# Performance work log

Measured on AMD Instinct MI355X. Metric: run time of the kernel, lower is better.

The kernel has to match this reference:

```python
"""One inference step (DEPTH=2 layers) of a hybrid causal decoder trunk, run for a prompt group and a sample group that share the same parameters.

Layer (sandwich norm, parallel gated branches):
  h = RMSNorm(x)
  one combined input projection h @ w_in -> [GDN q|k|v|z|beta|alpha, dilated-attn q|k|v (3 groups x 4 heads), pool channels, 3 merge gates]
  A: gated DeltaNet (causal short conv width 4 + SiLU on q/k/v, L2-normed q/k, per-head decay, chunked delta rule, gated RMSNorm output)
  B: dilated sliding-window attention, groups (128,1),(512,4),(2048,16), keys gathered by stride, NoPE; group outputs combined per head slot weighted by their softmax denominators
  C: multi-scale trailing mean pooling (windows 2/4/8/16 on 4 channel groups) minus the token, per-group linear map, per-channel scale
  merged = sum_i sigmoid(gate_i) * (branch_i @ w_br_i);  x = x + RMSNorm(merged @ w_out)
  x = x + RMSNorm(SwiGLU(RMSNorm(x)))

Inputs:
  x_prompt (BATCH, SEQ, D_MODEL); x_sample (DEC_BATCH, DEC_SEQ, D_MODEL)
  cache_win1 (DEPTH, DEC_BATCH, min(128, PAST_LEN), 2, H_G, HD_B)   k/v rows (index 0 = k, 1 = v) of group (128,1)
  cache_win2 (DEPTH, DEC_BATCH, min(512, PAST_LEN), 2, H_G, HD_B)   group (512,4)
  cache_win3 (DEPTH, DEC_BATCH, min(2048, PAST_LEN), 2, H_G, HD_B)  group (2048,16)
  state_gdn  (DEPTH, DEC_BATCH, H_A, DK_A, DV_A)   gated-delta matrix state
  state_conv (DEPTH, DEC_BATCH, CONV_K-1, CONV_CH)  last pre-conv q/k/v rows
  state_pool (DEPTH, DEC_BATCH, POOL_HIST, C_POOL)  last pool-input rows
  weights, each with a leading DEPTH axis.
Returns the tuple
  (y_prompt (BATCH, SEQ, D_MODEL), y_sample (DEC_BATCH, DEC_SEQ, D_MODEL),
   win1_prompt (DEPTH, BATCH, min(128, SEQ), 2, H_G, HD_B), win2_prompt (.., min(512, SEQ), ..), win3_prompt (.., min(2048, SEQ), ..),
   gdn_prompt (DEPTH, BATCH, H_A, DK_A, DV_A), conv_prompt (DEPTH, BATCH, CONV_K-1, CONV_CH), pool_prompt (DEPTH, BATCH, POOL_HIST, C_POOL),
   win1_sample (DEPTH, DEC_BATCH, min(128, PAST_LEN+DEC_SEQ), 2, H_G, HD_B), win2_sample, win3_sample,
   gdn_sample (DEPTH, DEC_BATCH, H_A, DK_A, DV_A), conv_sample (DEPTH, DEC_BATCH, CONV_K-1, CONV_CH), pool_sample (DEPTH, DEC_BATCH, POOL_HIST, C_POOL))
"""
import jax, jax.numpy as jnp
from jax import lax
import numpy as np

D_MODEL = 2048
BATCH = 4
SEQ = 2048
DEPTH = 2
DEC_BATCH = 32
DEC_SEQ = 4
PAST_LEN = 8192

H_A = 8
DK_A = 128
DV_A = 128
QK_A = H_A * DK_A
V_A = H_A * DV_A
CONV_K = 4
CONV_CH = 2 * QK_A + V_A
GDN_CHUNK = 64
DIL_GROUPS = ((128, 1), (512, 4), (2048, 16))
N_GROUPS = len(DIL_GROUPS)
H_G = 4
HD_B = 128
QKV_B = N_GROUPS * H_G * HD_B
OUT_B = H_G * HD_B
Q_BLOCK = 128
POOL_WINDOWS = (2, 4, 8, 16)
C_POOL = 1024
CG = C_POOL // len(POOL_WINDOWS)
POOL_HIST = max(POOL_WINDOWS) - 1
D_FF = ((8 * D_MODEL + 3 * 256 - 1) // (3 * 256)) * 256
EPS = 1e-6
L2_EPS = 1e-6
IN_SPLITS = (QK_A, QK_A, V_A, V_A, H_A, H_A, QKV_B, QKV_B, QKV_B, C_POOL, D_MODEL, D_MODEL, D_MODEL)
N_IN = sum(IN_SPLITS)


def _rms_norm(x, gain):
    xf = x.astype(jnp.float32)
    y = xf * lax.rsqrt(jnp.mean(xf * xf, axis=-1, keepdims=True) + EPS)
    return (y * gain.astype(jnp.float32)).astype(x.dtype)


def _split(x, sizes):
    cuts = [int(c) for c in np.cumsum(sizes)[:-1]]
    return jnp.split(x, cuts, axis=-1)


def _l2norm(x):
    return x * lax.rsqrt(jnp.sum(x * x, axis=-1, keepdims=True) + L2_EPS)


def _causal_conv(hist, u, w):
    T = u.shape[1]
    xp = jnp.concatenate([hist.astype(u.dtype), u], axis=1)
    out = xp[:, 0:T] * w[0]
    for j in range(1, CONV_K):
        out = out + xp[:, j:j + T] * w[j]
    return out, xp[:, -(CONV_K - 1):]


def _gdn_chunked(q, k, v, g, beta, s0, chunk):
    Bn, T, H, DK = q.shape
    DV = v.shape[-1]
    N = T // chunk

    def blocks(t):
        return t.reshape(Bn, N, chunk, H, t.shape[-1]).transpose(1, 0, 3, 2, 4)

    qc, kc, vc = blocks(q), blocks(k), blocks(v)
    gc = jnp.cumsum(g.reshape(Bn, N, chunk, H).transpose(1, 0, 3, 2), axis=-1)
    bc = beta.reshape(Bn, N, chunk, H).transpose(1, 0, 3, 2)
    incl = jnp.tril(jnp.ones((chunk, chunk), dtype=bool))
    strict = jnp.tril(jnp.ones((chunk, chunk), dtype=bool), k=-1)
    diff = gc[..., :, None] - gc[..., None, :]
    decay = jnp.where(incl, jnp.exp(jnp.where(incl, diff, 0.0)), 0.0)
    kb = kc * bc[..., None]
    lower = jnp.where(strict, jnp.einsum('nbhid,nbhjd->nbhij', kb, kc) * decay, 0.0)
    eye = jnp.eye(chunk, dtype=jnp.float32)
    tinv = lax.linalg.triangular_solve(eye + lower, jnp.broadcast_to(eye, lower.shape), left_side=True, lower=True)
    u = tinv @ (vc * bc[..., None])
    w = tinv @ (kb * jnp.exp(gc)[..., None])
    a_intra = jnp.where(incl, jnp.einsum('nbhid,nbhjd->nbhij', qc, kc) * decay, 0.0)

    def step(s, xs):
        qi, ki, ui, wi, gi, ai = xs
        v_new = ui - wi @ s
        o = (qi * jnp.exp(gi)[..., None]) @ s + ai @ v_new
        g_last = gi[..., -1]
        s = s * jnp.exp(g_last)[..., None, None] + jnp.einsum('bhcd,bhce->bhde', ki * jnp.exp(g_last[..., None] - gi)[..., None], v_new)
        return s, o

    s_final, o = lax.scan(step, s0, (qc, kc, u, w, gc, a_intra))
    o = o.transpose(1, 0, 3, 2, 4).reshape(Bn, T, H, DV)
    return o, s_final


def _dilated_group(q, k, v, q_idx, dil, n_back):
    dist = jnp.arange(n_back + 1) * dil
    idx = q_idx[:, None] - dist[None, :]
    valid = idx >= 0
    idx = jnp.maximum(idx, 0)
    kg = k[:, idx].astype(jnp.float32)
    vg = v[:, idx].astype(jnp.float32)
    s = jnp.einsum('bqhd,bqjhd->bqhj', q.astype(jnp.float32), kg) * (HD_B ** -0.5)
    s = jnp.where(valid[None, :, None, :], s, -jnp.inf)
    m = jnp.max(s, axis=-1)
    p = jnp.exp(s - m[..., None])
    return jnp.einsum('bqhj,bqjhd->bqhd', p, vg), m, jnp.sum(p, axis=-1)


def _dilated_mixture(qs, ks, vs, q_idxs):
    parts = [_dilated_group(q, k, v, qi, dil, win // dil)
             for q, k, v, qi, (win, dil) in zip(qs, ks, vs, q_idxs, DIL_GROUPS)]
    m_all = jnp.stack([pt[1] for pt in parts])
    e = jnp.exp(m_all - jnp.max(m_all, axis=0))
    num = sum(e[i][..., None] * parts[i][0] for i in range(N_GROUPS))
    den = sum(e[i] * parts[i][2] for i in range(N_GROUPS))
    return num / den[..., None]


def _dilated_prompt(q, k, v):
    Bn, S = q.shape[:2]
    nb = S // Q_BLOCK
    qb = q.reshape(Bn, nb, Q_BLOCK, N_GROUPS, H_G, HD_B).transpose(1, 0, 2, 3, 4, 5)
    k_g = [k[:, :, gi] for gi in range(N_GROUPS)]
    v_g = [v[:, :, gi] for gi in range(N_GROUPS)]

    def blk(args):
        i, qi = args
        q_idx = i * Q_BLOCK + jnp.arange(Q_BLOCK)
        return _dilated_mixture([qi[:, :, gi] for gi in range(N_GROUPS)], k_g, v_g, [q_idx] * N_GROUPS)

    o = lax.map(blk, (jnp.arange(nb), qb))
    return o.transpose(1, 0, 2, 3, 4).reshape(Bn, S, H_G, HD_B)


def _multiscale_pool(hist, u, pos):
    T = u.shape[1]
    xp = jnp.concatenate([hist.astype(u.dtype), u], axis=1)
    xf = xp.astype(jnp.float32)
    csum = jnp.concatenate([jnp.zeros_like(xf[:, :1]), jnp.cumsum(xf, axis=1)], axis=1)
    end = csum[:, POOL_HIST + 1:POOL_HIST + 1 + T]
    means = []
    for gi, win in enumerate(POOL_WINDOWS):
        ch = slice(gi * CG, (gi + 1) * CG)
        start = csum[:, POOL_HIST + 1 - win:POOL_HIST + 1 - win + T, ch]
        cnt = jnp.minimum(win, pos + 1).astype(jnp.float32)[None, :, None]
        means.append((end[..., ch] - start) / cnt)
    mixed = jnp.concatenate(means, axis=-1) - xf[:, POOL_HIST:]
    return mixed.astype(u.dtype), xp[:, -POOL_HIST:]


def _layer(x, lp, hist, prompt):
    (w_in, conv_w, a_log, dt_bias, gdn_gain, w_pool, pool_scale,
     w_br_a, w_br_b, w_br_c, w_out, w_gu, w_down,
     g_pre_mix, g_post_mix, g_pre_ffn, g_post_ffn) = lp
    conv_hist, s0, pool_hist, win_hists = hist
    Bn, T, _ = x.shape
    dt = x.dtype
    h = _rms_norm(x, g_pre_mix)
    (qa, ka, va, za, ba, aa, qb, kb, vb, uc, ga, gb, gc) = _split(h @ w_in, IN_SPLITS)

    qkv, conv_new = _causal_conv(conv_hist, jnp.concatenate([qa, ka, va], axis=-1), conv_w)
    qkv = jax.nn.silu(qkv).astype(jnp.float32)
    q, k, v = _split(qkv, (QK_A, QK_A, V_A))
    q = _l2norm(q.reshape(Bn, T, H_A, DK_A)) * (DK_A ** -0.5)
    k = _l2norm(k.reshape(Bn, T, H_A, DK_A))
    v = v.reshape(Bn, T, H_A, DV_A)
    beta = jax.nn.sigmoid(ba.astype(jnp.float32))
    g = -jnp.exp(a_log.astype(jnp.float32)) * jax.nn.softplus(aa.astype(jnp.float32) + dt_bias.astype(jnp.float32))
    chunk = GDN_CHUNK if prompt else T
    o, s_new = _gdn_chunked(q, k, v, g, beta, s0.astype(jnp.float32), chunk)
    o = o * lax.rsqrt(jnp.mean(o * o, axis=-1, keepdims=True) + EPS) * gdn_gain.astype(jnp.float32)
    o = o * jax.nn.silu(za.astype(jnp.float32).reshape(Bn, T, H_A, DV_A))
    out_a = o.reshape(Bn, T, V_A).astype(dt)

    qb = qb.reshape(Bn, T, N_GROUPS, H_G, HD_B)
    kb = kb.reshape(Bn, T, N_GROUPS, H_G, HD_B)
    vb = vb.reshape(Bn, T, N_GROUPS, H_G, HD_B)
    kv_new = [jnp.stack([kb[:, :, gi], vb[:, :, gi]], axis=2) for gi in range(N_GROUPS)]
    if prompt:
        ob = _dilated_prompt(qb, kb, vb)
        kv_all = kv_new
    else:
        kv_all = [jnp.concatenate([win_hists[gi].astype(dt), kv_new[gi]], axis=1) for gi in range(N_GROUPS)]
        q_idxs = [kv.shape[1] - T + jnp.arange(T) for kv in kv_all]
        ob = _dilated_mixture([qb[:, :, gi] for gi in range(N_GROUPS)],
                              [kv[:, :, 0] for kv in kv_all], [kv[:, :, 1] for kv in kv_all], q_idxs)
    win_new = [kv_all[gi][:, -win:] for gi, (win, _) in enumerate(DIL_GROUPS)]
    out_b = ob.reshape(Bn, T, OUT_B).astype(dt)

    pos = jnp.arange(T) + (0 if prompt else PAST_LEN)
    pooled, pool_new = _multiscale_pool(pool_hist, uc, pos)
    oc = jnp.einsum('btgc,gcd->btgd', pooled.reshape(Bn, T, len(POOL_WINDOWS), CG), w_pool).reshape(Bn, T, C_POOL) * pool_scale

    merged = (jax.nn.sigmoid(ga) * (out_a @ w_br_a)
              + jax.nn.sigmoid(gb) * (out_b @ w_br_b)
              + jax.nn.sigmoid(gc) * (oc @ w_br_c))
    x = x + _rms_norm(merged @ w_out, g_post_mix)

    gate, up = _split(_rms_norm(x, g_pre_ffn) @ w_gu, (D_FF, D_FF))
    x = x + _rms_norm((jax.nn.silu(gate) * up) @ w_down, g_post_ffn)
    return x, (win_new[0], win_new[1], win_new[2], s_new.astype(dt), conv_new, pool_new)


def setup_inputs(seed: int = 0) -> dict:
    key = jax.random.key(seed)
    ks = jax.random.split(key, 32)
    f32 = jnp.float32

    def nrm(k, shape, s=1.0):
        return jax.random.normal(k, shape, f32) * s

    wb = [min(win, PAST_LEN) for win, _ in DIL_GROUPS]
    return {
        'x_prompt': nrm(ks[0], (BATCH, SEQ, D_MODEL)),
        'x_sample': nrm(ks[1], (DEC_BATCH, DEC_SEQ, D_MODEL)),
        'cache_win1': nrm(ks[2], (DEPTH, DEC_BATCH, wb[0], 2, H_G, HD_B)),
        'cache_win2': nrm(ks[3], (DEPTH, DEC_BATCH, wb[1], 2, H_G, HD_B)),
        'cache_win3': nrm(ks[4], (DEPTH, DEC_BATCH, wb[2], 2, H_G, HD_B)),
        'state_gdn': nrm(ks[5], (DEPTH, DEC_BATCH, H_A, DK_A, DV_A), 0.1),
        'state_conv': nrm(ks[6], (DEPTH, DEC_BATCH, CONV_K - 1, CONV_CH)),
        'state_pool': nrm(ks[7], (DEPTH, DEC_BATCH, POOL_HIST, C_POOL)),
        'w_in': nrm(ks[8], (DEPTH, D_MODEL, N_IN), D_MODEL ** -0.5),
        'conv_w': nrm(ks[9], (DEPTH, CONV_K, CONV_CH), CONV_K ** -0.5),
        'a_log': jnp.log(jax.random.uniform(ks[10], (DEPTH, H_A), f32, 1.0, 16.0)),
        'dt_bias': jnp.log(jnp.expm1(jax.random.uniform(ks[11], (DEPTH, H_A), f32, 1e-3, 0.1))),
        'gdn_gain': 1.0 + nrm(ks[12], (DEPTH, DV_A), 0.02),
        'w_pool': nrm(ks[13], (DEPTH, len(POOL_WINDOWS), CG, CG), CG ** -0.5),
        'pool_scale': 1.0 + nrm(ks[14], (DEPTH, C_POOL), 0.02),
        'w_br_a': nrm(ks[15], (DEPTH, V_A, D_MODEL), V_A ** -0.5),
        'w_br_b': nrm(ks[16], (DEPTH, OUT_B, D_MODEL), OUT_B ** -0.5),
        'w_br_c': nrm(ks[17], (DEPTH, C_POOL, D_MODEL), C_POOL ** -0.5),
        'w_out': nrm(ks[18], (DEPTH, D_MODEL, D_MODEL), D_MODEL ** -0.5),
        'w_gu': nrm(ks[19], (DEPTH, D_MODEL, 2 * D_FF), D_MODEL ** -0.5),
        'w_down': nrm(ks[20], (DEPTH, D_FF, D_MODEL), D_FF ** -0.5),
        'g_pre_mix': 1.0 + nrm(ks[21], (DEPTH, D_MODEL), 0.02),
        'g_post_mix': 1.0 + nrm(ks[22], (DEPTH, D_MODEL), 0.02),
        'g_pre_ffn': 1.0 + nrm(ks[23], (DEPTH, D_MODEL), 0.02),
        'g_post_ffn': 1.0 + nrm(ks[24], (DEPTH, D_MODEL), 0.02),
    }


def reference(x_prompt, x_sample, cache_win1, cache_win2, cache_win3, state_gdn, state_conv, state_pool,
              w_in, conv_w, a_log, dt_bias, gdn_gain, w_pool, pool_scale, w_br_a, w_br_b, w_br_c,
              w_out, w_gu, w_down, g_pre_mix, g_post_mix, g_pre_ffn, g_post_ffn):
    yp, ys = x_prompt, x_sample
    bp = x_prompt.shape[0]
    dt = x_prompt.dtype
    new_p, new_s = [], []
    for l in range(DEPTH):
        lp = (w_in[l], conv_w[l], a_log[l], dt_bias[l], gdn_gain[l], w_pool[l], pool_scale[l],
              w_br_a[l], w_br_b[l], w_br_c[l], w_out[l], w_gu[l], w_down[l],
              g_pre_mix[l], g_post_mix[l], g_pre_ffn[l], g_post_ffn[l])
        hist_p = (jnp.zeros((bp, CONV_K - 1, CONV_CH), dt),
                  jnp.zeros((bp, H_A, DK_A, DV_A), jnp.float32),
                  jnp.zeros((bp, POOL_HIST, C_POOL), dt),
                  None)
        yp, st_p = _layer(yp, lp, hist_p, True)
        hist_s = (state_conv[l], state_gdn[l], state_pool[l], (cache_win1[l], cache_win2[l], cache_win3[l]))
        ys, st_s = _layer(ys, lp, hist_s, False)
        new_p.append(st_p)
        new_s.append(st_s)
    pw1, pw2, pw3, pgdn, pconv, ppool = [jnp.stack([st[i] for st in new_p], axis=0) for i in range(6)]
    sw1, sw2, sw3, sgdn, sconv, spool = [jnp.stack([st[i] for st in new_s], axis=0) for i in range(6)]
    return (yp, ys, pw1, pw2, pw3, pgdn, pconv, ppool, sw1, sw2, sw3, sgdn, sconv, spool)
```

## Files before the change

### kernel.hip

```cpp
#include <hip/hip_runtime.h>
#include <cstdio>
#include <cstdint>

#ifndef MK_ONE_LAUNCH
#define MK_ONE_LAUNCH 1
#endif

#define GAS __attribute__((address_space(1)))
#define LAS __attribute__((address_space(3)))
typedef unsigned short bf16;
typedef unsigned v4u __attribute__((ext_vector_type(4)));
typedef unsigned v2u __attribute__((ext_vector_type(2)));
typedef float f32x4 __attribute__((ext_vector_type(4)));
typedef float f32x2 __attribute__((ext_vector_type(2)));
typedef short bf16x8 __attribute__((ext_vector_type(8)));

constexpr int D = 2048, BATCH = 4, SEQ = 2048, DEPTH = 2, DB = 32, DS = 4;
constexpr int MP = BATCH * SEQ;
constexpr int MS = DB * DS;
constexpr int MV = MP + MS;
constexpr int MT = 8448;
constexpr int HA = 8, CONVCH = 3072;
constexpr int CPOOL = 1024, PHIST = 15;
constexpr int DFF = 5632;
constexpr int NIN_SRC = 15888, NIN = 15872;
constexpr int PC_ZA = 3072, PC_QB = 4096, PC_KB = 5632, PC_VB = 7168, PC_UC = 8704, PC_GATE = 9728;
constexpr float EPS = 1e-6f;
constexpr size_t O_YP = 0, O_YS = O_YP + (size_t)MP * D, O_PW1 = O_YS + (size_t)MS * D;
constexpr size_t O_PW2 = O_PW1 + (size_t)2 * 4 * 128 * 1024, O_PW3 = O_PW2 + (size_t)2 * 4 * 512 * 1024, O_PGDN = O_PW3 + (size_t)2 * 4 * 2048 * 1024;
constexpr size_t O_PCONV = O_PGDN + (size_t)2 * 4 * 8 * 16384, O_PPOOL = O_PCONV + (size_t)2 * 4 * 3 * 3072, O_SW1 = O_PPOOL + (size_t)2 * 4 * 15 * 1024;
constexpr size_t O_SW2 = O_SW1 + (size_t)2 * 32 * 128 * 1024, O_SW3 = O_SW2 + (size_t)2 * 32 * 512 * 1024, O_SGDN = O_SW3 + (size_t)2 * 32 * 2048 * 1024;
constexpr size_t O_SCONV = O_SGDN + (size_t)2 * 32 * 8 * 16384, O_SPOOL = O_SCONV + (size_t)2 * 32 * 3 * 3072, O_END = O_SPOOL + (size_t)2 * 32 * 15 * 1024;
static_assert(O_END == 226426880ull, "output size");

constexpr size_t WS_CTL = 0, CTL_BYTES = 1u << 20;
constexpr size_t SZ_WIN = (size_t)NIN * D * 2, SZ_WBRA = (size_t)D * 1024 * 2, SZ_WBRB = (size_t)D * 512 * 2, SZ_WBRC = (size_t)D * 1024 * 2, SZ_WPOOL = (size_t)4 * 256 * 256 * 2;
constexpr size_t SZ_WOUT = (size_t)D * D * 2, SZ_WGU = (size_t)2 * DFF * D * 2, SZ_WDOWN = (size_t)D * DFF * 2;
constexpr size_t WO_IN = 0, WO_BRA = WO_IN + SZ_WIN, WO_BRB = WO_BRA + SZ_WBRA, WO_BRC = WO_BRB + SZ_WBRB, WO_POOL = WO_BRC + SZ_WBRC, WO_OUT = WO_POOL + SZ_WPOOL;
constexpr size_t WO_GU = WO_OUT + SZ_WOUT, WO_DOWN = WO_GU + SZ_WGU, WL_BYTES = WO_DOWN + SZ_WDOWN;
constexpr size_t WS_W = CTL_BYTES;
constexpr size_t WS_H = WS_W + 2 * WL_BYTES;
constexpr size_t WS_PROJ = WS_H + (size_t)MT * D * 2;
constexpr size_t WS_GB = WS_PROJ + (size_t)MT * NIN * 2;
constexpr size_t WS_TOK = WS_GB + (size_t)MT * 16 * 4;
constexpr size_t WS_QN = WS_TOK + (size_t)MT * 8 * 16;
constexpr size_t WS_KN = WS_QN + (size_t)MT * 1024 * 2;
constexpr size_t WS_VV = WS_KN + (size_t)MT * 1024 * 2;
constexpr size_t WS_ORAW = WS_VV + (size_t)MT * 1024 * 2;
constexpr size_t WS_POOLED = WS_ORAW + (size_t)MT * 1024 * 4;
constexpr size_t WS_OUTA = WS_POOLED + (size_t)MT * 1024 * 2;
constexpr size_t WS_OUTB = WS_OUTA + (size_t)MT * 1024 * 2;
constexpr size_t WS_OC = WS_OUTB + (size_t)MT * 512 * 2;
constexpr size_t WS_MERGED = WS_OC + (size_t)MT * 1024 * 2;
constexpr size_t WS_Y = WS_MERGED + (size_t)MT * D * 2;
constexpr size_t WS_X1 = WS_Y + (size_t)MT * D * 2;
constexpr size_t WS_X2 = WS_X1 + (size_t)MT * D * 4;
constexpr size_t WS_ACT = WS_X2 + (size_t)MT * D * 4;
constexpr size_t WS_VT = WS_ACT + (size_t)MT * DFF * 2;
constexpr size_t WS_OBG = WS_VT + (size_t)BATCH * 3 * 4 * 128 * 2048 * 2;
constexpr size_t WS_AST = WS_OBG + (size_t)3 * MP * 512 * 2;
constexpr size_t WS_END = WS_AST + (size_t)3 * MP * 4 * 8;
static_assert(WS_END < 2000000000ull, "workspace");

namespace pg8 {
#define PG8_LAS __attribute__((address_space(3)))
typedef unsigned short bf16_t;
typedef unsigned u32x4 __attribute__((ext_vector_type(4)));
constexpr int BM = 256, BK = 64, HALF = 128, HTB = HALF * BK * 2, STAGE_BYTES = 8 * HTB, NXCD = 8, WGM = 8;
__host__ __device__ __forceinline__ int lds_byte(int r, int c) { const int st = (r >> 4) * 2 + (c >> 5), rr = r & 15, cc = c & 31, ob = rr * 64 + cc * 2; return st * 1024 + (ob ^ (((ob >> 9) & 1) << 5)); }
__host__ __device__ __forceinline__ void stage_rc(int b, int& R, int& C) { const int st = b / 1024, sb = b % 1024, swz = sb ^ (((sb >> 9) & 1) << 5); R = (st >> 1) * 16 + swz / 64; C = (st & 1) * 32 + (swz % 64) / 2; }
__host__ __device__ __forceinline__ int perm32(int rho) { const int n = rho >> 4, i = rho & 15; return 8 * (i >> 2) + 4 * n + (i & 3); }
struct Unit { int pm, pn; };
struct Gemm { const bf16_t* A; const bf16_t* Bt; int lda, ldb, K; int a_pn_step; };
struct StaticOrder {
    int nM, nN, nwg, G, c;
    __host__ __device__ void init(int M, int N, int G_, int c_) { nM = M / BM; nN = N / BM; nwg = nM * nN; G = G_; c = c_; }
    __host__ __device__ bool next(int i, Unit& u) const {
        const long L = (long)i * G + c; if (L >= nwg) return false;
        int wgid = (int)L; { const int q = nwg / NXCD, r = nwg % NXCD, xcd = wgid % NXCD, off = wgid / NXCD; wgid = (xcd < r ? xcd * (q + 1) : r * (q + 1) + (xcd - r) * q) + off; }
        const int nig = WGM * nN, gid = wgid / nig, fm = gid * WGM, gsz = (nM - fm) < WGM ? (nM - fm) : WGM;
        u.pm = fm + ((wgid % nig) % gsz); u.pn = (wgid % nig) / gsz; return true;
    }
    __device__ __forceinline__ void a_ready(const Unit&) const {}
    __device__ __forceinline__ void done(const Unit&) const {}
};
__device__ __forceinline__ unsigned cvt_pk_bf16(float lo, float hi) { unsigned r; asm volatile("v_cvt_pk_bf16_f32 %0, %1, %2" : "=v"(r) : "v"(lo), "v"(hi)); return r; }

template <class Epi, class Sched, bool ALIGN_EPI = true>
__device__ __forceinline__ void gemm_phase(PG8_LAS unsigned char* lds, const Gemm g, const Sched& S, const Epi& E) {
    int tid = threadIdx.x; asm volatile("" : "+v"(tid));
    const int wid = __builtin_amdgcn_readfirstlane(tid >> 6), lane = tid & 63, wr = wid >> 2, wc = wid & 3, fr = lane & 15, fq = lane >> 4;
    int K = g.K; asm volatile("" : "+s"(K));
    const int nt = K / BK;
    unsigned voffA[2], voffB[2];
#pragma unroll
    for (int i = 0; i < 2; ++i) { int R, C; stage_rc(tid * 16 + i * 8192, R, C); const int Rb = ((R & ~31) + perm32(R & 31));
        voffA[i] = (unsigned)(R * g.lda + C) * 2u; voffB[i] = (unsigned)(Rb * g.ldb + C) * 2u; }
    const size_t kstep = (size_t)(BK * 2);
    const size_t hstepA = (size_t)HALF * g.lda * 2, hstepB = (size_t)HALF * g.ldb * 2;
    const size_t tstepA = 2 * hstepA, tstepB = 2 * hstepB;
    const unsigned ldsw = (unsigned)wid * 1024u;
    const int aoff = lds_byte(wr * 64 + fr, fq * 8), boff = lds_byte(wc * 32 + fr, fq * 8);
#define PG8_SA(b, h) (((b) * 2 + (h)) * HTB)
#define PG8_SB(b, h) ((4 + (b) * 2 + (h)) * HTB)
#define PG8_STAGE(bufoff, gbase, voff) do { _Pragma("unroll") for (int _i = 0; _i < 2; ++_i) \
        __builtin_amdgcn_global_load_lds((const unsigned*)((const char*)(gbase) + (voff)[_i]), (PG8_LAS unsigned*)(lds + (bufoff) + ldsw + _i * 8192), 16, 0, 0); } while (0)
#define PG8_LDA(dst, b, h) do { _Pragma("unroll") for (int m = 0; m < 4; ++m) _Pragma("unroll") for (int k = 0; k < 2; ++k) dst[m][k] = *(const PG8_LAS bf16x8*)(lds + PG8_SA(b, h) + aoff + m * 2048 + k * 1024); } while (0)
#define PG8_LDB(dst, b, h) do { _Pragma("unroll") for (int n = 0; n < 2; ++n) _Pragma("unroll") for (int k = 0; k < 2; ++k) dst[n][k] = *(const PG8_LAS bf16x8*)(lds + PG8_SB(b, h) + boff + n * 2048 + k * 1024); } while (0)
#define PG8_MMA(ai, bj, At, Bt) do { __builtin_amdgcn_s_setprio(1); _Pragma("unroll") for (int m = 0; m < 4; ++m) _Pragma("unroll") for (int n = 0; n < 2; ++n) _Pragma("unroll") for (int k = 0; k < 2; ++k) \
        acc[ai][bj][m][n] = __builtin_amdgcn_mfma_f32_16x16x32_bf16(Bt[n][k], At[m][k], acc[ai][bj][m][n], 0, 0, 0); __builtin_amdgcn_s_setprio(0); } while (0)
#define PG8_WAIT_V(n) asm volatile("s_waitcnt vmcnt(" #n ")" ::: "memory")
#define PG8_WAIT_L(n) asm volatile("s_waitcnt lgkmcnt(" #n ")" ::: "memory")
#define PG8_BAR __builtin_amdgcn_s_barrier()
#define PG8_SCHED __builtin_amdgcn_sched_barrier(0)
    Unit cur, nxt; int ui = 0;
    if (!S.next(0, cur)) return;
    f32x4 acc[2][2][4][2];
#pragma unroll
    for (int a = 0; a < 2; ++a)
#pragma unroll
        for (int b = 0; b < 2; ++b)
#pragma unroll
            for (int m = 0; m < 4; ++m)
#pragma unroll
                for (int n = 0; n < 2; ++n) acc[a][b][m][n] = (f32x4){0.f, 0.f, 0.f, 0.f};
    bf16x8 At[4][2], B0[2][2], B1[2][2];
    const char* cA = (const char*)g.A + (size_t)cur.pm * tstepA + (size_t)cur.pn * (size_t)g.a_pn_step; const char* cB = (const char*)g.Bt + (size_t)cur.pn * tstepB;
    S.a_ready(cur);
    PG8_STAGE(PG8_SB(0, 0), cB, voffB); PG8_STAGE(PG8_SB(0, 1), cB + hstepB, voffB); PG8_STAGE(PG8_SA(0, 0), cA, voffA); PG8_STAGE(PG8_SA(0, 1), cA + hstepA, voffA);
    if (wr == 1) PG8_BAR;
    PG8_WAIT_V(2); PG8_BAR;
    PG8_STAGE(PG8_SB(1, 0), cB + kstep, voffB); PG8_STAGE(PG8_SA(1, 0), cA + kstep, voffA); PG8_STAGE(PG8_SB(1, 1), cB + hstepB + kstep, voffB);
    PG8_WAIT_V(6); PG8_BAR;
    for (;;) {
        const bool has_next = S.next(ui + 1, nxt);
        const char* nA = has_next ? (const char*)g.A + (size_t)nxt.pm * tstepA + (size_t)nxt.pn * (size_t)g.a_pn_step : cA; const char* nB = has_next ? (const char*)g.Bt + (size_t)nxt.pn * tstepB : cB;
        for (int t = 0; t < nt; t += 2) {
            const bool last = (t == nt - 2);
            const char* a1 = cA + (size_t)(t + 1) * kstep;
            const char* a2 = last ? nA : cA + (size_t)(t + 2) * kstep; const char* b2 = last ? nB : cB + (size_t)(t + 2) * kstep;
            const char* a3 = a2 + kstep; const char* b3 = b2 + kstep;
            if (last && has_next) S.a_ready(nxt);
            PG8_LDB(B0, 0, 0); PG8_LDB(B1, 0, 1); PG8_SCHED; PG8_LDA(At, 0, 0); PG8_STAGE(PG8_SA(1, 1), a1 + hstepA, voffA);
            PG8_WAIT_V(8); PG8_WAIT_L(0); PG8_BAR; PG8_MMA(0, 0, At, B0); PG8_MMA(0, 1, At, B1); PG8_BAR; PG8_SCHED;
            PG8_LDA(At, 0, 1); PG8_STAGE(PG8_SB(0, 0), b2, voffB); PG8_STAGE(PG8_SB(0, 1), b2 + hstepB, voffB); PG8_STAGE(PG8_SA(0, 0), a2, voffA);
            PG8_WAIT_V(8); PG8_WAIT_L(0); PG8_BAR; PG8_MMA(1, 0, At, B0); PG8_MMA(1, 1, At, B1); PG8_BAR; PG8_SCHED;
            PG8_LDB(B0, 1, 0); PG8_LDB(B1, 1, 1); PG8_SCHED; PG8_LDA(At, 1, 0); PG8_STAGE(PG8_SA(0, 1), a2 + hstepA, voffA);
            PG8_WAIT_V(8); PG8_WAIT_L(0); PG8_BAR; PG8_MMA(0, 0, At, B0); PG8_MMA(0, 1, At, B1); PG8_BAR; PG8_SCHED;
            PG8_LDA(At, 1, 1); PG8_STAGE(PG8_SB(1, 0), b3, voffB); PG8_STAGE(PG8_SB(1, 1), b3 + hstepB, voffB); PG8_STAGE(PG8_SA(1, 0), a3, voffA);
            PG8_WAIT_V(8); PG8_WAIT_L(0); PG8_BAR; PG8_MMA(1, 0, At, B0); PG8_MMA(1, 1, At, B1); PG8_BAR; PG8_SCHED;
        }
        if constexpr (ALIGN_EPI) { if (wr == 0) PG8_BAR; }
        E(acc, cur, wr, wc, fr, fq); S.done(cur);
        if (!has_next) break;
#pragma unroll
        for (int a = 0; a < 2; ++a)
#pragma unroll
            for (int b = 0; b < 2; ++b)
#pragma unroll
                for (int m = 0; m < 4; ++m)
#pragma unroll
                    for (int n = 0; n < 2; ++n) acc[a][b][m][n] = (f32x4){0.f, 0.f, 0.f, 0.f};
        cur = nxt; cA = nA; cB = nB; ++ui;
        if constexpr (ALIGN_EPI) { if (wr == 1) PG8_BAR; }
    }
    PG8_WAIT_V(0);
    if constexpr (!ALIGN_EPI) { if (wr == 0) PG8_BAR; }
    PG8_BAR;
#undef PG8_SA
#undef PG8_SB
#undef PG8_STAGE
#undef PG8_LDA
#undef PG8_LDB
#undef PG8_MMA
#undef PG8_WAIT_V
#undef PG8_WAIT_L
#undef PG8_BAR
#undef PG8_SCHED
}
}

#define LDS_WAIT() asm volatile("s_waitcnt lgkmcnt(0)" ::: "memory")
#define VM_WAIT() asm volatile("s_waitcnt vmcnt(0)" ::: "memory")
__device__ __forceinline__ unsigned f2bf(float f) { unsigned u = __builtin_bit_cast(unsigned, f); return (u + 0x7fffu + ((u >> 16) & 1u)) >> 16; }
typedef __bf16 bf16v2 __attribute__((ext_vector_type(2)));
__device__ __forceinline__ unsigned pk2(float lo, float hi) { const f32x2 v = {lo, hi}; return __builtin_bit_cast(unsigned, __builtin_convertvector(v, bf16v2)); }
__device__ __forceinline__ float bf_lo(unsigned u) { return __builtin_bit_cast(float, u << 16); }
__device__ __forceinline__ float bf_hi(unsigned u) { return __builtin_bit_cast(float, u & 0xffff0000u); }
__device__ __forceinline__ float bf1(bf16 b) { return __builtin_bit_cast(float, ((unsigned)b) << 16); }
__device__ __forceinline__ void unpack8(const v4u u, float (&x)[8]) { x[0] = bf_lo(u.x); x[1] = bf_hi(u.x); x[2] = bf_lo(u.y); x[3] = bf_hi(u.y); x[4] = bf_lo(u.z); x[5] = bf_hi(u.z); x[6] = bf_lo(u.w); x[7] = bf_hi(u.w); }
__device__ __forceinline__ v4u pack8(const float (&x)[8]) { v4u o; o.x = pk2(x[0], x[1]); o.y = pk2(x[2], x[3]); o.z = pk2(x[4], x[5]); o.w = pk2(x[6], x[7]); return o; }
__device__ __forceinline__ float wave_sum(float v) {
#pragma unroll
    for (int o = 1; o < 64; o <<= 1) v += __shfl_xor(v, o);
    return v;
}
__device__ __forceinline__ float wave_max(float v) {
#pragma unroll
    for (int o = 1; o < 64; o <<= 1) v = fmaxf(v, __shfl_xor(v, o));
    return v;
}
__device__ __forceinline__ float sigm(float x) { return 1.f / (1.f + __expf(-x)); }
__device__ __forceinline__ float silu(float x) { return x / (1.f + __expf(-x)); }

#define XB_TMO      128
#define XB_XCNT(j)  (256  + 64 * (j))
#define XB_XSUB(j)  (1280 + 64 * (j))
#define XB_XGEN(j)  (2304 + 64 * (j))
#define XB_TOP      3328
#define XB_TOPGEN   3392
#define XCD_BAR_WORDS 3456
#define XB_SPIN_CAP (1u << 18)
__device__ __forceinline__ unsigned xb_ld(unsigned* p)              { return __hip_atomic_load(p, __ATOMIC_RELAXED, __HIP_MEMORY_SCOPE_AGENT); }
__device__ __forceinline__ unsigned xb_add(unsigned* p, unsigned v) { return __hip_atomic_fetch_add(p, v, __ATOMIC_RELAXED, __HIP_MEMORY_SCOPE_AGENT); }
__device__ __forceinline__ unsigned xb_xcc_id() { return (unsigned)__builtin_amdgcn_s_getreg((3 << 11) | 20) & 0xFu; }
#define XB_SPIN(cond, bar) do { unsigned _sp = 0; while (cond) { __builtin_amdgcn_s_sleep(1); \
    if ((++_sp & 255u) == 0u) { if (xb_ld(&(bar)[XB_TMO])) break; if (_sp > XB_SPIN_CAP) { atomicAdd(&(bar)[XB_TMO], 1u); break; } } } } while (0)
struct XcdBarrier { unsigned* bar; unsigned x; volatile LAS unsigned* st; };
__device__ __forceinline__ XcdBarrier xcd_barrier_post(unsigned* bar, volatile LAS unsigned* st) {
    XcdBarrier b; b.bar = bar; b.x = xb_xcc_id(); b.st = st;
    if (threadIdx.x == 0) (void)xb_add(&bar[XB_XCNT(b.x)], 1u);
    return b;
}
__device__ __forceinline__ void xcd_barrier_complete(unsigned* bar, unsigned x, unsigned& nloc, unsigned& nx) {
    const unsigned G = gridDim.x * gridDim.y * gridDim.z;
    unsigned sum, cnt, mine, sp = 0u;
    for (;;) {
        sum = 0u; cnt = 0u; mine = 0u;
#pragma unroll
        for (unsigned j = 0; j < 16; ++j) { const unsigned c = xb_ld(&bar[XB_XCNT(j)]); sum += c; cnt += (c > 0u) ? 1u : 0u; mine = (j == x) ? c : mine; }
        if (sum == G) break;
        __builtin_amdgcn_s_sleep(1);
        if ((++sp & 255u) == 0u) { if (xb_ld(&bar[XB_TMO])) break; if (sp > XB_SPIN_CAP) { atomicAdd(&bar[XB_TMO], 1u); break; } }
    }
    nloc = mine > 0u ? mine : 1u; nx = cnt > 0u ? cnt : 1u;
}
__device__ __forceinline__ void xcd_barrier(const XcdBarrier& b) {
    asm volatile("s_waitcnt vmcnt(0)" ::: "memory");
    __syncthreads();
    if (threadIdx.x == 0) {
        unsigned* bar = b.bar;
        __builtin_amdgcn_s_waitcnt(0);
        unsigned nloc = b.st[0], nx = b.st[1];
        if (nloc == 0u) { xcd_barrier_complete(bar, b.x, nloc, nx); b.st[0] = nloc; b.st[1] = nx; }
        const unsigned old = xb_add(&bar[XB_XSUB(b.x)], 1u);
        const unsigned gen = old / nloc;
        if (old + 1u == (gen + 1u) * nloc) {
            __builtin_amdgcn_fence(__ATOMIC_RELEASE, "agent");
            asm volatile("s_waitcnt vmcnt(0)" ::: "memory");
            const unsigned og = xb_add(&bar[XB_TOP], 1u);
            const unsigned tg = og / nx;
            if (og + 1u == (tg + 1u) * nx) xb_add(&bar[XB_TOPGEN], 1u);
            else XB_SPIN(xb_ld(&bar[XB_TOPGEN]) == tg, bar);
            __builtin_amdgcn_fence(__ATOMIC_ACQUIRE, "agent");
            xb_add(&bar[XB_XGEN(b.x)], 1u);
            asm volatile("s_waitcnt vmcnt(0)" ::: "memory");
        } else {
            XB_SPIN(xb_ld(&bar[XB_XGEN(b.x)]) == gen, bar);
            __builtin_amdgcn_fence(__ATOMIC_ACQUIRE, "agent");
            asm volatile("s_waitcnt vmcnt(0)" ::: "memory");
        }
    }
    __syncthreads();
}

constexpr int NWAVES = 8;
constexpr int RING_BYTES = 131072, LDSCTL_OFF = RING_BYTES, MISC_OFF = LDSCTL_OFF + 320, LDS_BYTES = 147456;
constexpr int CW_BAR = 4096;

struct Args { const float* in[25]; float* out; unsigned char* ws; int ph_lo, ph_hi; };
struct Frame {
    LAS unsigned char* lds;
    int tid, lane, wave, vcu, G;
    const float* const* in; float* out; unsigned char* ws;
};

__device__ __forceinline__ int launder(int x) { asm volatile("" : "+v"(x)); return x; }
#define RELANE(F0) Frame F = F0; F.lane = launder(F0.lane); F.tid = launder(F0.tid)

struct EpiStore {
    bf16* O; int ldc; int sig_pn;
    __device__ __forceinline__ void operator()(const f32x4 (&acc)[2][2][4][2], const pg8::Unit& u, int wr, int wc, int fr, int fq) const {
        const int row0 = u.pm * 256 + wr * 64 + fr, col0 = u.pn * 256 + wc * 32 + 8 * fq; const bool sg = u.pn >= sig_pn;
#pragma unroll
        for (int ai = 0; ai < 2; ++ai)
#pragma unroll
            for (int m = 0; m < 4; ++m) { bf16* rowp = O + (size_t)(row0 + ai * 128 + m * 16) * ldc + col0;
#pragma unroll
                for (int bj = 0; bj < 2; ++bj) { f32x4 v0 = acc[ai][bj][m][0], v1 = acc[ai][bj][m][1];
                    if (sg) {
#pragma unroll
                        for (int j = 0; j < 4; ++j) { v0[j] = sigm(v0[j]); v1[j] = sigm(v1[j]); } }
                    v4u w; w.x = pg8::cvt_pk_bf16(v0[0], v0[1]); w.y = pg8::cvt_pk_bf16(v0[2], v0[3]); w.z = pg8::cvt_pk_bf16(v1[0], v1[1]); w.w = pg8::cvt_pk_bf16(v1[2], v1[3]);
                    *(v4u*)(rowp + bj * 128) = w; } }
    }
};
template <bool ACCUM> struct EpiMerge {
    bf16* O; const bf16* gate;
    __device__ __forceinline__ void operator()(const f32x4 (&acc)[2][2][4][2], const pg8::Unit& u, int wr, int wc, int fr, int fq) const {
        const int row0 = u.pm * 256 + wr * 64 + fr, col0 = u.pn * 256 + wc * 32 + 8 * fq;
#pragma unroll
        for (int ai = 0; ai < 2; ++ai)
#pragma unroll
            for (int m = 0; m < 4; ++m) { const int row = row0 + ai * 128 + m * 16; bf16* rowp = O + (size_t)row * D + col0; const bf16* gp = gate + (size_t)row * NIN + col0;
#pragma unroll
                for (int bj = 0; bj < 2; ++bj) {
                    float gv[8]; unpack8(*(const v4u*)(gp + bj * 128), gv);
                    float o[8];
#pragma unroll
                    for (int j = 0; j < 4; ++j) { o[j] = acc[ai][bj][m][0][j] * gv[j]; o[4 + j] = acc[ai][bj][m][1][j] * gv[4 + j]; }
                    if (ACCUM) { float p[8]; unpack8(*(const v4u*)(rowp + bj * 128), p);
#pragma unroll
                        for (int j = 0; j < 8; ++j) o[j] += p[j]; }
                    v4u w; w.x = pg8::cvt_pk_bf16(o[0], o[1]); w.y = pg8::cvt_pk_bf16(o[2], o[3]); w.z = pg8::cvt_pk_bf16(o[4], o[5]); w.w = pg8::cvt_pk_bf16(o[6], o[7]);
                    *(v4u*)(rowp + bj * 128) = w; }
                asm volatile("" ::: "memory"); }
    }
};
struct EpiSwiglu {
    bf16* O;
    __device__ __forceinline__ void operator()(const f32x4 (&acc)[2][2][4][2], const pg8::Unit& u, int wr, int wc, int fr, int fq) const {
        const int row0 = u.pm * 256 + wr * 64 + fr, col0 = u.pn * 128 + wc * 32 + 8 * fq;
#pragma unroll
        for (int ai = 0; ai < 2; ++ai)
#pragma unroll
            for (int m = 0; m < 4; ++m) { bf16* rowp = O + (size_t)(row0 + ai * 128 + m * 16) * DFF + col0;
                float o[8];
#pragma unroll
                for (int j = 0; j < 4; ++j) { o[j] = silu(acc[ai][0][m][0][j]) * acc[ai][1][m][0][j]; o[4 + j] = silu(acc[ai][0][m][1][j]) * acc[ai][1][m][1][j]; }
                v4u w; w.x = pg8::cvt_pk_bf16(o[0], o[1]); w.y = pg8::cvt_pk_bf16(o[2], o[3]); w.z = pg8::cvt_pk_bf16(o[4], o[5]); w.w = pg8::cvt_pk_bf16(o[6], o[7]);
                *(v4u*)rowp = w; }
    }
};

__device__ __forceinline__ void transpose_item(const float* W, int ldw, int src_col0, int k0, bf16* WT, int ldt, int dst_row0, LAS float* scr, int lane, const float* rscale = nullptr) {
#pragma unroll 8
    for (int i = 0; i < 32; ++i) { const int kk = 2 * i + (lane >> 5); scr[kk * 33 + (lane & 31)] = W[(size_t)(k0 + kk) * ldw + src_col0 + (lane & 31)]; }
    LDS_WAIT(); asm volatile("" ::: "memory");
    const int c = lane & 7;
#pragma unroll
    for (int j = 0; j < 4; ++j) { const int n = (lane >> 3) + 8 * j; const LAS float* s = scr + (8 * c) * 33 + n; const float m = rscale ? rscale[n] : 1.f;
        v4u o; o.x = pk2(s[0 * 33] * m, s[1 * 33] * m); o.y = pk2(s[2 * 33] * m, s[3 * 33] * m); o.z = pk2(s[4 * 33] * m, s[5 * 33] * m); o.w = pk2(s[6 * 33] * m, s[7 * 33] * m);
        *(v4u*)(WT + (size_t)(dst_row0 + n) * ldt + k0 + 8 * c) = o; }
    LDS_WAIT(); asm volatile("" ::: "memory");
}
constexpr int IT_IN = 32 * 496, IT_BRA = 16 * 64, IT_BRB = 8 * 64, IT_BRC = 16 * 64, IT_POOL = 4 * 4 * 8, IT_OUT = 32 * 64, IT_GU = 32 * 352, IT_DOWN = 88 * 64;
constexpr int IT_LAYER = IT_IN + IT_BRA + IT_BRB + IT_BRC + IT_POOL + IT_OUT + IT_GU + IT_DOWN;
__device__ __forceinline__ void weight_item(Frame& F0, int l, int r, LAS float* scr) {
    RELANE(F0);
    unsigned char* wl = F.ws + WS_W + (size_t)l * WL_BYTES; const int lane = F.lane;
    if (r < IT_IN) { const int kb = r / 496, nb = r % 496, n0 = nb * 32; transpose_item(F.in[8] + (size_t)l * D * NIN_SRC, NIN_SRC, n0 + (n0 >= 4096 ? 16 : 0), kb * 64, (bf16*)(wl + WO_IN), D, n0, scr, lane); return; } r -= IT_IN;
    if (r < IT_BRA) { const int kb = r / 64, nb = r % 64; transpose_item(F.in[15] + (size_t)l * 1024 * D, D, nb * 32, kb * 64, (bf16*)(wl + WO_BRA), 1024, nb * 32, scr, lane); return; } r -= IT_BRA;
    if (r < IT_BRB) { const int kb = r / 64, nb = r % 64; transpose_item(F.in[16] + (size_t)l * 512 * D, D, nb * 32, kb * 64, (bf16*)(wl + WO_BRB), 512, nb * 32, scr, lane); return; } r -= IT_BRB;
    if (r < IT_BRC) { const int kb = r / 64, nb = r % 64; transpose_item(F.in[17] + (size_t)l * 1024 * D, D, nb * 32, kb * 64, (bf16*)(wl + WO_BRC), 1024, nb * 32, scr, lane); return; } r -= IT_BRC;
    if (r < IT_POOL) { const int g = r / 32, kb = (r % 32) / 8, nb = r % 8; transpose_item(F.in[13] + (size_t)(l * 4 + g) * 65536, 256, nb * 32, kb * 64, (bf16*)(wl + WO_POOL) + (size_t)g * 65536, 256, nb * 32, scr, lane, F.in[14] + (size_t)l * CPOOL + g * 256 + nb * 32); return; } r -= IT_POOL;
    if (r < IT_OUT) { const int kb = r / 64, nb = r % 64; transpose_item(F.in[18] + (size_t)l * D * D, D, nb * 32, kb * 64, (bf16*)(wl + WO_OUT), D, nb * 32, scr, lane); return; } r -= IT_OUT;
    if (r < IT_GU) { const int kb = r / 352, nb = r % 352, n0 = nb * 32, pn = n0 >> 8, bj = (n0 >> 7) & 1, rr = n0 & 127;
        transpose_item(F.in[19] + (size_t)l * D * 2 * DFF, 2 * DFF, bj * DFF + 128 * pn + rr, kb * 64, (bf16*)(wl + WO_GU), D, n0, scr, lane); return; } r -= IT_GU;
    { const int kb = r / 64, nb = r % 64; transpose_item(F.in[20] + (size_t)l * DFF * D, D, nb * 32, kb * 64, (bf16*)(wl + WO_DOWN), DFF, nb * 32, scr, lane); }
}

__device__ __forceinline__ void stage_wba(Frame& F0, int l) {
    RELANE(F0);
    LAS float* Wl = (LAS float*)F.lds; const float* w = F.in[8] + (size_t)l * D * NIN_SRC + 4096;
    for (int k = F.tid; k < D; k += NWAVES * 64) { const float* p = w + (size_t)k * NIN_SRC;
        const f32x4 a = *(const f32x4*)p, b = *(const f32x4*)(p + 4), c = *(const f32x4*)(p + 8), d = *(const f32x4*)(p + 12);
        Wl[0 * D + k] = a.x; Wl[1 * D + k] = a.y; Wl[2 * D + k] = a.z; Wl[3 * D + k] = a.w; Wl[4 * D + k] = b.x; Wl[5 * D + k] = b.y; Wl[6 * D + k] = b.z; Wl[7 * D + k] = b.w;
        Wl[8 * D + k] = c.x; Wl[9 * D + k] = c.y; Wl[10 * D + k] = c.z; Wl[11 * D + k] = c.w; Wl[12 * D + k] = d.x; Wl[13 * D + k] = d.y; Wl[14 * D + k] = d.z; Wl[15 * D + k] = d.w; }
    __syncthreads();
}
__device__ __forceinline__ void thin_rows(Frame& F0, const float* xa, const float* xb, const bf16* Y, const float* gpost, float* xout, const float* gpre, bool do_ba, int l_ba) {
    RELANE(F0);
    const int lane = F.lane, gw = F.vcu * NWAVES + F.wave, NGW = F.G * NWAVES;
    bf16* H = (bf16*)(F.ws + WS_H); float* GB = (float*)(F.ws + WS_GB);
    const LAS float* Wl = (const LAS float*)F.lds;
    for (int r = gw; r < MV; r += NGW) {
        const float* xr = (r < MP) ? xa + (size_t)r * D : xb + (size_t)(r - MP) * D;
        f32x4 v[8];
#pragma unroll
        for (int j = 0; j < 8; ++j) v[j] = *(const f32x4*)(xr + 4 * lane + 256 * j);
        if (Y) {
            const bf16* yr = Y + (size_t)r * D; f32x4 y[8]; float ss = 0.f;
#pragma unroll
            for (int j = 0; j < 8; ++j) { const v2u u = *(const v2u*)(yr + 4 * lane + 256 * j); y[j] = (f32x4){bf_lo(u.x), bf_hi(u.x), bf_lo(u.y), bf_hi(u.y)}; ss += (y[j].x * y[j].x + y[j].y * y[j].y) + (y[j].z * y[j].z + y[j].w * y[j].w); }
            const float rstd = rsqrtf(wave_sum(ss) * (1.f / D) + EPS);
#pragma unroll
            for (int j = 0; j < 8; ++j) { const f32x4 g = *(const f32x4*)(gpost + 4 * lane + 256 * j); v[j] = v[j] + y[j] * rstd * g; }
        }
        if (xout) {
#pragma unroll
            for (int j = 0; j < 8; ++j) *(f32x4*)(xout + (size_t)r * D + 4 * lane + 256 * j) = v[j];
        }
        if (gpre) {
            float ss = 0.f;
#pragma unroll
            for (int j = 0; j < 8; ++j) ss += (v[j].x * v[j].x + v[j].y * v[j].y) + (v[j].z * v[j].z + v[j].w * v[j].w);
            const float rstd = rsqrtf(wave_sum(ss) * (1.f / D) + EPS);
#pragma unroll
            for (int j = 0; j < 8; ++j) { const f32x4 g = *(const f32x4*)(gpre + 4 * lane + 256 * j); v[j] = v[j] * rstd * g;
                v2u o; o.x = pk2(v[j].x, v[j].y); o.y = pk2(v[j].z, v[j].w); *(v2u*)(H + (size_t)r * D + 4 * lane + 256 * j) = o; }
            if (do_ba) {
                float mine = 0.f;
#pragma unroll 1
                for (int c = 0; c < 16; ++c) { float p = 0.f;
#pragma unroll
                    for (int j = 0; j < 8; ++j) { const f32x4 w = *(const LAS f32x4*)(Wl + c * D + 256 * j + 4 * lane); p += (v[j].x * w.x + v[j].y * w.y) + (v[j].z * w.z + v[j].w * w.w); }
                    p = wave_sum(p); if (lane == c) mine = p; }
                if (lane < 16) { float o;
                    if (lane < 8) o = sigm(mine);
                    else { const float al = F.in[10][l_ba * HA + lane - 8], dtb = F.in[11][l_ba * HA + lane - 8]; const float z = mine + dtb; const float sp = fmaxf(z, 0.f) + log1pf(__expf(-fabsf(z))); o = -__expf(al) * sp; }
                    GB[(size_t)r * 16 + lane] = o; }
            }
        }
    }
}

__device__ __forceinline__ void prep_rows(Frame& F0, int l) {
    RELANE(F0);
    const int lane = F.lane, gw = F.vcu * NWAVES + F.wave, NGW = F.G * NWAVES;
    const bf16* PROJ = (const bf16*)(F.ws + WS_PROJ); const float* GB = (const float*)(F.ws + WS_GB); f32x4* TOK = (f32x4*)(F.ws + WS_TOK);
    bf16* QN = (bf16*)(F.ws + WS_QN); bf16* KN = (bf16*)(F.ws + WS_KN); bf16* VV = (bf16*)(F.ws + WS_VV); bf16* POOLED = (bf16*)(F.ws + WS_POOLED);
    const float* convw = F.in[9] + (size_t)l * 4 * CONVCH;
    float* out = F.out;
    for (int r = gw; r < MV; r += NGW) {
        const bool samp = r >= MP; const int b = samp ? (r - MP) / DS : r / SEQ, t = samp ? (r - MP) % DS : r % SEQ;
        const bf16* prow = PROJ + (size_t)r * NIN;
        const float* chist = F.in[6] + (size_t)(l * DB + b) * 3 * CONVCH;
        const float* phist = F.in[7] + (size_t)(l * DB + b) * PHIST * CPOOL;
        float qf[2][8], qk[2] = {0.f, 0.f};
#pragma unroll
        for (int j = 0; j < 6; ++j) {
            const int c0 = 512 * j + 8 * lane; float acc[8];
#pragma unroll
            for (int i = 0; i < 8; ++i) acc[i] = 0.f;
#pragma unroll
            for (int tap = 0; tap < 4; ++tap) {
                const int tt = t - 3 + tap; float xv[8];
                if (tt >= 0) unpack8(*(const v4u*)(prow + (ptrdiff_t)(tap - 3) * NIN + c0), xv);
                else if (samp) { const float* hp = chist + (size_t)(tt + 3) * CONVCH + c0; const f32x4 a = *(const f32x4*)hp, bq = *(const f32x4*)(hp + 4); xv[0] = a.x; xv[1] = a.y; xv[2] = a.z; xv[3] = a.w; xv[4] = bq.x; xv[5] = bq.y; xv[6] = bq.z; xv[7] = bq.w; }
                else {
#pragma unroll
                    for (int i = 0; i < 8; ++i) xv[i] = 0.f; }
                const f32x4 w0 = *(const f32x4*)(convw + tap * CONVCH + c0), w1 = *(const f32x4*)(convw + tap * CONVCH + c0 + 4);
                acc[0] += xv[0] * w0.x; acc[1] += xv[1] * w0.y; acc[2] += xv[2] * w0.z; acc[3] += xv[3] * w0.w; acc[4] += xv[4] * w1.x; acc[5] += xv[5] * w1.y; acc[6] += xv[6] * w1.z; acc[7] += xv[7] * w1.w;
            }
            float ss = 0.f;
#pragma unroll
            for (int i = 0; i < 8; ++i) { acc[i] = silu(acc[i]); ss += acc[i] * acc[i]; }
            if (j < 4) {
                ss += __shfl_xor(ss, 1); ss += __shfl_xor(ss, 2); ss += __shfl_xor(ss, 4); ss += __shfl_xor(ss, 8);
                const float sc = rsqrtf(ss + 1e-6f) * (j < 2 ? 0.08838834764831845f : 1.f);
#pragma unroll
                for (int i = 0; i < 8; ++i) acc[i] *= sc;
            }
            if (j < 2) {
#pragma unroll
                for (int i = 0; i < 8; ++i) qf[j][i] = acc[i];
                *(v4u*)(QN + (size_t)r * 1024 + c0) = pack8(acc);
            } else if (j < 4) {
                float p = 0.f;
#pragma unroll
                for (int i = 0; i < 8; ++i) p += qf[j - 2][i] * acc[i];
                p += __shfl_xor(p, 1); p += __shfl_xor(p, 2); p += __shfl_xor(p, 4); p += __shfl_xor(p, 8);
                qk[j - 2] = p;
                *(v4u*)(KN + (size_t)r * 1024 + (c0 - 1024)) = pack8(acc);
            } else *(v4u*)(VV + (size_t)r * 1024 + (c0 - 2048)) = pack8(acc);
        }
        if ((lane & 15) == 0) {
#pragma unroll
            for (int jj = 0; jj < 2; ++jj) { const int hd = 4 * jj + (lane >> 4); const float g = GB[(size_t)r * 16 + 8 + hd], be = GB[(size_t)r * 16 + hd];
                TOK[(size_t)r * 8 + hd] = (f32x4){__expf(g), be, qk[jj], g}; }
        }
#pragma unroll
        for (int j = 0; j < 2; ++j) {
            const int c0 = 512 * j + 8 * lane, gi = c0 >> 8, win = 2 << gi; float sum[8], self[8];
#pragma unroll
            for (int i = 0; i < 8; ++i) { sum[i] = 0.f; self[i] = 0.f; }
            for (int i = 0; i < 16; ++i) {
                if (i < win) {
                    const int tt = t - i; float xv[8];
                    if (tt >= 0) unpack8(*(const v4u*)(prow - (ptrdiff_t)i * NIN + PC_UC + c0), xv);
                    else if (samp) { const float* hp = phist + (size_t)(PHIST + tt) * CPOOL + c0; const f32x4 a = *(const f32x4*)hp, bq = *(const f32x4*)(hp + 4); xv[0] = a.x; xv[1] = a.y; xv[2] = a.z; xv[3] = a.w; xv[4] = bq.x; xv[5] = bq.y; xv[6] = bq.z; xv[7] = bq.w; }
                    else {
#pragma unroll
                        for (int e = 0; e < 8; ++e) xv[e] = 0.f; }
#pragma unroll
                    for (int e = 0; e < 8; ++e) { sum[e] += xv[e]; if (i == 0) self[e] = xv[e]; }
                }
            }
            const float cnt = samp ? (float)win : (float)(win < t + 1 ? win : t + 1); const float inv = 1.f / cnt; float o[8];
#pragma unroll
            for (int e = 0; e < 8; ++e) o[e] = sum[e] * inv - self[e];
            *(v4u*)(POOLED + (size_t)r * 1024 + c0) = pack8(o);
        }
        {
            const int ci = samp ? t - 1 : t - (SEQ - 3);
            if (ci >= 0) { float* dst = out + (samp ? O_SCONV + ((size_t)(l * DB + b) * 3 + ci) * CONVCH : O_PCONV + ((size_t)(l * BATCH + b) * 3 + ci) * CONVCH);
#pragma unroll
                for (int j = 0; j < 6; ++j) { const int c0 = 512 * j + 8 * lane; float xv[8]; unpack8(*(const v4u*)(prow + c0), xv);
                    *(f32x4*)(dst + c0) = (f32x4){xv[0], xv[1], xv[2], xv[3]}; *(f32x4*)(dst + c0 + 4) = (f32x4){xv[4], xv[5], xv[6], xv[7]}; } }
            const int pi = samp ? 11 + t : t - (SEQ - PHIST);
            if (pi >= 0) { float* dst = out + (samp ? O_SPOOL + ((size_t)(l * DB + b) * PHIST + pi) * CPOOL : O_PPOOL + ((size_t)(l * BATCH + b) * PHIST + pi) * CPOOL);
#pragma unroll
                for (int j = 0; j < 2; ++j) { const int c0 = 512 * j + 8 * lane; float xv[8]; unpack8(*(const v4u*)(prow + PC_UC + c0), xv);
                    *(f32x4*)(dst + c0) = (f32x4){xv[0], xv[1], xv[2], xv[3]}; *(f32x4*)(dst + c0 + 4) = (f32x4){xv[4], xv[5], xv[6], xv[7]}; } }
            if (samp && t == 0) {
                float* dst = out + O_SPOOL + (size_t)(l * DB + b) * PHIST * CPOOL; const float* src = phist + 4 * CPOOL;
                for (int i = lane; i < 11 * CPOOL / 4; i += 64) *(f32x4*)(dst + 4 * i) = *(const f32x4*)(src + 4 * i);
            }
#pragma unroll
            for (int gi = 0; gi < 3; ++gi) {
                const int win = 128 << (2 * gi); const int w = samp ? win - DS + t : t - (SEQ - win);
                if (w >= 0) {
                    const size_t obase = samp ? (gi == 0 ? O_SW1 : gi == 1 ? O_SW2 : O_SW3) : (gi == 0 ? O_PW1 : gi == 1 ? O_PW2 : O_PW3);
                    float* dst = out + obase + ((size_t)(l * (samp ? DB : BATCH) + b) * win + w) * 1024;
#pragma unroll
                    for (int kv = 0; kv < 2; ++kv) { float xv[8]; unpack8(*(const v4u*)(prow + (kv ? PC_VB : PC_KB) + gi * 512 + 8 * lane), xv);
                        *(f32x4*)(dst + kv * 512 + 8 * lane) = (f32x4){xv[0], xv[1], xv[2], xv[3]}; *(f32x4*)(dst + kv * 512 + 8 * lane + 4) = (f32x4){xv[4], xv[5], xv[6], xv[7]}; }
                }
            }
        }
    }
}

__device__ __forceinline__ void gdn_scan_item(Frame& F0, int row0, int T, int h, int s, const float* S0, float* Sout) {
    RELANE(F0);
    const int lane = F.lane, dvl = lane & 3, kg = lane >> 2;
    const bf16* QN = (const bf16*)(F.ws + WS_QN); const bf16* KN = (const bf16*)(F.ws + WS_KN); const bf16* VV = (const bf16*)(F.ws + WS_VV);
    const f32x4* TOK = (const f32x4*)(F.ws + WS_TOK); float* ORAW = (float*)(F.ws + WS_ORAW);
    float S[8];
#pragma unroll
    for (int i = 0; i < 8; ++i) S[i] = S0 ? S0[(size_t)(8 * kg + i) * 128 + 4 * s + dvl] : 0.f;
#pragma unroll 2
    for (int t = 0; t < T; ++t) {
        const size_t r = (size_t)(row0 + t);
        float kf[8], qf[8]; unpack8(*(const v4u*)(KN + r * 1024 + h * 128 + 8 * kg), kf); unpack8(*(const v4u*)(QN + r * 1024 + h * 128 + 8 * kg), qf);
        const float v = bf1(VV[r * 1024 + h * 128 + 4 * s + dvl]);
        const f32x4 tk = TOK[r * 8 + h];
        float rk = 0.f, rq = 0.f;
#pragma unroll
        for (int i = 0; i < 8; ++i) { rk += kf[i] * S[i]; rq += qf[i] * S[i]; }
        rk += __shfl_xor(rk, 4); rq += __shfl_xor(rq, 4); rk += __shfl_xor(rk, 8); rq += __shfl_xor(rq, 8);
        rk += __shfl_xor(rk, 16); rq += __shfl_xor(rq, 16); rk += __shfl_xor(rk, 32); rq += __shfl_xor(rq, 32);
        const float a = tk.x, d = tk.y * (v - a * rk), o = a * rq + tk.z * d;
#pragma unroll
        for (int i = 0; i < 8; ++i) S[i] = a * S[i] + kf[i] * d;
        if (kg == 0) ORAW[r * 1024 + h * 128 + 4 * s + dvl] = o;
    }
#pragma unroll
    for (int i = 0; i < 8; ++i) Sout[(size_t)(8 * kg + i) * 128 + 4 * s + dvl] = S[i];
}


template <int CTRL> __device__ __forceinline__ float dpp_f(float x) { return __builtin_bit_cast(float, __builtin_amdgcn_update_dpp(0, __builtin_bit_cast(int, x), CTRL, 0xf, 0xf, true)); }
__device__ __forceinline__ float row16_sum(float x) { x += dpp_f<0xB1>(x); x += dpp_f<0x4E>(x); x += dpp_f<0x124>(x); x += dpp_f<0x128>(x); return x; }
constexpr int SCAN_WAVE_LDS = 2 * 8192 + 512 + 512;
__device__ __forceinline__ void gdn_scan_prompt(Frame& F0, int l, int item) {
    RELANE(F0);
    const int lane = F.lane, kg = lane & 15, dvl = lane >> 4;
    const int s = item & 31, bh = item >> 5, b = bh >> 3, h = bh & 7, row0 = SEQ * b;
    LAS unsigned char* base = F.lds + F.wave * SCAN_WAVE_LDS;
    const bf16* QN = (const bf16*)(F.ws + WS_QN); const bf16* KN = (const bf16*)(F.ws + WS_KN); const bf16* VV = (const bf16*)(F.ws + WS_VV);
    const f32x4* TOK = (const f32x4*)(F.ws + WS_TOK); float* ORAW = (float*)(F.ws + WS_ORAW);
    const bf16* kqsrc = ((lane & 31) < 16 ? KN : QN) + (size_t)(row0 + (lane >> 5)) * 1024 + h * 128 + 8 * (lane & 15);
    const f32x4* toksrc = TOK + (size_t)(row0 + (lane & 15)) * 8 + h;
    const bf16* vsrc = VV + (size_t)(row0 + (lane & 15)) * 1024 + h * 128 + 4 * s;
    float S[8];
#pragma unroll
    for (int i = 0; i < 8; ++i) S[i] = 0.f;
    v4u R[8]; f32x4 Rt = (f32x4){0.f, 0.f, 0.f, 0.f}; v2u Rv = (v2u){0u, 0u};
#define SCAN_LOAD(blk) do { _Pragma("unroll") for (int i = 0; i < 8; ++i) R[i] = *(const v4u*)(kqsrc + (size_t)((blk) * 16 + 2 * i) * 1024); \
        if (lane < 16) { Rt = toksrc[(size_t)(blk) * 16 * 8]; Rv = *(const v2u*)(vsrc + (size_t)(blk) * 16 * 1024); } } while (0)
#define SCAN_WRITE(bufsel) do { _Pragma("unroll") for (int i = 0; i < 8; ++i) *(LAS v4u*)(base + (bufsel) * 8192 + (lane + 64 * i) * 16) = R[i]; \
        if (lane < 16) { *(LAS f32x4*)(base + 16384 + (bufsel) * 256 + lane * 16) = Rt; *(LAS f32x4*)(base + 16896 + (bufsel) * 256 + lane * 16) = (f32x4){bf_lo(Rv.x), bf_hi(Rv.x), bf_lo(Rv.y), bf_hi(Rv.y)}; } } while (0)
    SCAN_LOAD(0); SCAN_WRITE(0);
    constexpr int NBLK = SEQ / 16;
#pragma unroll 1
    for (int blk = 0; blk < NBLK; ++blk) {
        const int cur = blk & 1;
        if (blk + 1 < NBLK) SCAN_LOAD(blk + 1);
        const LAS unsigned char* kb = base + cur * 8192 + kg * 16; const LAS unsigned char* tb = base + 16384 + cur * 256; const LAS unsigned char* vb = base + 16896 + cur * 256 + dvl * 4;
        float osel = 0.f;
#pragma unroll
        for (int j = 0; j < 16; ++j) {
            float kf[8], qf[8]; unpack8(*(const LAS v4u*)(kb + j * 512), kf); unpack8(*(const LAS v4u*)(kb + j * 512 + 256), qf);
            const f32x4 tk = *(const LAS f32x4*)(tb + j * 16); const float v = *(const LAS float*)(vb + j * 16);
            float rk = 0.f, rq = 0.f;
#pragma unroll
            for (int i = 0; i < 8; ++i) { rk += kf[i] * S[i]; rq += qf[i] * S[i]; }
            rk = row16_sum(rk); rq = row16_sum(rq);
            const float a = tk.x, d = tk.y * (v - a * rk), o = a * rq + tk.z * d;
#pragma unroll
            for (int i = 0; i < 8; ++i) S[i] = a * S[i] + kf[i] * d;
            osel = (kg == j) ? o : osel;
        }
        ORAW[(size_t)(row0 + blk * 16 + kg) * 1024 + h * 128 + 4 * s + dvl] = osel;
        if (blk + 1 < NBLK) SCAN_WRITE(cur ^ 1);
    }
#undef SCAN_LOAD
#undef SCAN_WRITE
    float* Sout = F.out + O_PGDN + (size_t)((l * BATCH + b) * HA + h) * 16384;
#pragma unroll
    for (int i = 0; i < 8; ++i) Sout[(size_t)(8 * kg + i) * 128 + 4 * s + dvl] = S[i];
}

template <bool SAMP>
__device__ __forceinline__ void attn_item(Frame& F0, int l, int r, int hh) {
    RELANE(F0);
    const int lane = F.lane; const bf16* PROJ = (const bf16*)(F.ws + WS_PROJ);
    const int b = SAMP ? (r - MP) / DS : r / SEQ, t = SAMP ? (r - MP) % DS : r % SEQ;
    float sc[3][3];
#pragma unroll
    for (int g = 0; g < 3; ++g) {
        const int dil = 1 << (2 * g), win = 128 * dil;
        const bf16* qp = PROJ + (size_t)r * NIN + PC_QB + g * 512 + hh * 128;
        const float* cache = F.in[2 + g] + (size_t)(l * DB + b) * win * 1024;
#pragma unroll
        for (int rd = 0; rd < 3; ++rd) {
            const int jj = lane + 64 * rd; bool valid = jj <= 128; const bf16* kp16 = nullptr; const float* kp32 = nullptr;
            if (!SAMP) { valid = valid && (t - jj * dil >= 0); if (valid) kp16 = PROJ + (size_t)(r - jj * dil) * NIN + PC_KB + g * 512 + hh * 128; }
            else if (valid) { const int idx = win + t - jj * dil; if (idx >= win) kp16 = PROJ + (size_t)(MP + DS * b + idx - win) * NIN + PC_KB + g * 512 + hh * 128; else kp32 = cache + (size_t)idx * 1024 + hh * 128; }
            float s = 0.f;
            if (valid) {
                if (kp16) {
#pragma unroll 4
                    for (int c = 0; c < 16; ++c) { float q8[8], k8[8]; unpack8(*(const v4u*)(qp + 8 * c), q8); unpack8(*(const v4u*)(kp16 + 8 * c), k8);
#pragma unroll
                        for (int i = 0; i < 8; ++i) s += q8[i] * k8[i]; }
                } else {
#pragma unroll 4
                    for (int c = 0; c < 16; ++c) { float q8[8]; unpack8(*(const v4u*)(qp + 8 * c), q8); const f32x4 k0 = *(const f32x4*)(kp32 + 8 * c), k1 = *(const f32x4*)(kp32 + 8 * c + 4);
                        s += q8[0] * k0.x + q8[1] * k0.y + q8[2] * k0.z + q8[3] * k0.w + q8[4] * k1.x + q8[5] * k1.y + q8[6] * k1.z + q8[7] * k1.w; }
                }
            }
            sc[g][rd] = valid ? s * 0.08838834764831845f : -INFINITY;
        }
    }
    float mx = -INFINITY;
#pragma unroll
    for (int g = 0; g < 3; ++g)
#pragma unroll
        for (int rd = 0; rd < 3; ++rd) mx = fmaxf(mx, sc[g][rd]);
    mx = wave_max(mx);
    float ls = 0.f;
#pragma unroll
    for (int g = 0; g < 3; ++g)
#pragma unroll
        for (int rd = 0; rd < 3; ++rd) { sc[g][rd] = __expf(sc[g][rd] - mx); ls += sc[g][rd]; }
    ls = wave_sum(ls);
    float a0 = 0.f, a1 = 0.f;
#pragma unroll
    for (int g = 0; g < 3; ++g) {
        const int dil = 1 << (2 * g), win = 128 * dil;
        const float* cache = F.in[2 + g] + (size_t)(l * DB + b) * win * 1024;
#pragma unroll
        for (int rd = 0; rd < 3; ++rd) {
            const int njl = rd < 2 ? 64 : 1;
#pragma unroll 4
            for (int jl = 0; jl < njl; ++jl) {
                const int jj = jl + 64 * rd;
                const float pj = __builtin_bit_cast(float, __builtin_amdgcn_readlane(__builtin_bit_cast(int, sc[g][rd]), jl));
                float v0, v1;
                if (!SAMP) { int kr = r - jj * dil; if (t - jj * dil < 0) kr = r; const unsigned u = *(const unsigned*)(PROJ + (size_t)kr * NIN + PC_VB + g * 512 + hh * 128 + 2 * lane); v0 = bf_lo(u); v1 = bf_hi(u); }
                else { const int idx = win + t - jj * dil;
                    if (idx >= win) { const unsigned u = *(const unsigned*)(PROJ + (size_t)(MP + DS * b + idx - win) * NIN + PC_VB + g * 512 + hh * 128 + 2 * lane); v0 = bf_lo(u); v1 = bf_hi(u); }
                    else { const f32x2 vv = *(const f32x2*)(cache + (size_t)idx * 1024 + 512 + hh * 128 + 2 * lane); v0 = vv.x; v1 = vv.y; } }
                a0 += pj * v0; a1 += pj * v1;
            }
        }
    }
    const float inv = 1.f / ls;
    *(unsigned*)((bf16*)(F.ws + WS_OUTB) + (size_t)r * 512 + hh * 128 + 2 * lane) = pk2(a0 * inv, a1 * inv);
}


constexpr int VT_PITCH = 144, VT_WAVE_LDS = 64 * VT_PITCH, VT_ITEMS = BATCH * 3 * 4 * 2 * 32;
__device__ __forceinline__ void vt_item(Frame& F0, int item) {
    RELANE(F0);
    const int lane = F.lane; LAS unsigned char* T = F.lds + F.wave * VT_WAVE_LDS;
    const int ch = item & 31, dh = (item >> 5) & 1, hh = (item >> 6) & 3, bg = item >> 8, g = bg % 3, b = bg / 3;
    const int dil = 1 << (2 * g), Lc = SEQ >> (2 * g), pos0 = ch * 64, rho = pos0 / Lc, i0 = pos0 % Lc;
    const bf16* PROJ = (const bf16*)(F.ws + WS_PROJ); bf16* VT = (bf16*)(F.ws + WS_VT);
    const bf16* src = PROJ + ((size_t)b * SEQ + (size_t)(i0 + lane) * dil + rho) * NIN + PC_VB + g * 512 + hh * 128 + 64 * dh;
    v4u x[8];
#pragma unroll
    for (int c = 0; c < 8; ++c) x[c] = *(const v4u*)(src + 8 * c);
#pragma unroll
    for (int c = 0; c < 8; ++c) { const unsigned w[4] = {x[c].x, x[c].y, x[c].z, x[c].w};
#pragma unroll
        for (int e = 0; e < 4; ++e) { *(LAS unsigned short*)(T + (8 * c + 2 * e) * VT_PITCH + 2 * lane) = (unsigned short)(w[e] & 0xffffu); *(LAS unsigned short*)(T + (8 * c + 2 * e + 1) * VT_PITCH + 2 * lane) = (unsigned short)(w[e] >> 16); } }
    asm volatile("s_waitcnt lgkmcnt(0)" ::: "memory");
    bf16* dst = VT + ((size_t)((b * 3 + g) * 4 + hh) * 128 + 64 * dh) * 2048 + pos0;
#pragma unroll
    for (int it = 0; it < 8; ++it) { const int p = lane + 64 * it, row = p >> 3, cc = p & 7; const v4u v = *(const LAS v4u*)(T + row * VT_PITCH + 16 * cc); *(v4u*)(dst + (size_t)row * 2048 + 8 * cc) = v; }
    asm volatile("s_waitcnt lgkmcnt(0)" ::: "memory");
}

typedef float f32x16 __attribute__((ext_vector_type(16)));
constexpr int ATT_UNITS = BATCH * 4 * 192;
__device__ __forceinline__ void attn_unit(Frame& F0, int unit) {
    RELANE(F0);
    const int lane = F.lane, r = lane & 31, h = lane >> 5;
    const int bh = unit / 192, b = bh >> 2, hh = bh & 3, u = unit % 192, g = u >> 6, v = u & 63;
    const int dil = 1 << (2 * g), ntpc = 64 >> (2 * g), rho = v / ntpc, i0 = (v % ntpc) * 32, Lc = SEQ >> (2 * g);
    const bf16* PROJ = (const bf16*)(F.ws + WS_PROJ);
    const bf16* cbase = PROJ + ((size_t)b * SEQ + rho) * NIN + g * 512 + hh * 128 + 8 * h;
    const bf16* qp = cbase + (size_t)(i0 + r) * dil * NIN + PC_QB;
    bf16x8 qf[8];
#pragma unroll
    for (int ks = 0; ks < 8; ++ks) qf[ks] = *(const bf16x8*)(qp + 16 * ks);
    f32x16 st[5]; float mx = -1e30f;
#pragma unroll
    for (int kt = 0; kt < 5; ++kt) {
        const int k0 = i0 - 128 + 32 * kt;
#pragma unroll
        for (int i = 0; i < 16; ++i) st[kt][i] = -1e30f;
        if (k0 >= 0) {
            const bf16* kp = cbase + (size_t)(k0 + r) * dil * NIN + PC_KB;
            f32x16 acc;
#pragma unroll
            for (int i = 0; i < 16; ++i) acc[i] = 0.f;
#pragma unroll
            for (int ks = 0; ks < 8; ++ks) acc = __builtin_amdgcn_mfma_f32_32x32x16_bf16(*(const bf16x8*)(kp + 16 * ks), qf[ks], acc, 0, 0, 0);
#pragma unroll
            for (int i = 0; i < 16; ++i) { const int row = (i & 3) + 8 * (i >> 2) + 4 * h; float sv = acc[i];
                if (kt == 0 && row < r) sv = -1e30f;
                if (kt == 4 && row > r) sv = -1e30f;
                st[kt][i] = sv; mx = fmaxf(mx, sv); }
        }
    }
    mx = fmaxf(mx, __shfl_xor(mx, 32));
    const float c = 0.08838834764831845f * 1.4426950408889634f, mc = mx * c; float ls = 0.f;
#pragma unroll
    for (int kt = 0; kt < 5; ++kt)
#pragma unroll
        for (int i = 0; i < 16; ++i) { const float p = __builtin_amdgcn_exp2f(st[kt][i] * c - mc); st[kt][i] = p; ls += p; }
    ls += __shfl_xor(ls, 32);
    f32x16 ot[4];
#pragma unroll
    for (int dt = 0; dt < 4; ++dt)
#pragma unroll
        for (int i = 0; i < 16; ++i) ot[dt][i] = 0.f;
    const bf16* vt = (const bf16*)(F.ws + WS_VT) + ((size_t)((b * 3 + g) * 4 + hh) * 128 + r) * 2048 + rho * Lc + 4 * h;
#pragma unroll
    for (int kt = 0; kt < 5; ++kt) {
        const int k0 = i0 - 128 + 32 * kt;
        if (k0 >= 0) {
#pragma unroll
            for (int sp = 0; sp < 2; ++sp) {
                v4u pu; pu.x = pk2(st[kt][8 * sp + 0], st[kt][8 * sp + 1]); pu.y = pk2(st[kt][8 * sp + 2], st[kt][8 * sp + 3]); pu.z = pk2(st[kt][8 * sp + 4], st[kt][8 * sp + 5]); pu.w = pk2(st[kt][8 * sp + 6], st[kt][8 * sp + 7]);
                const bf16x8 pf = __builtin_bit_cast(bf16x8, pu);
#pragma unroll
                for (int dt = 0; dt < 4; ++dt) {
                    const bf16* vp = vt + (size_t)(32 * dt) * 2048 + k0 + 16 * sp;
                    const v2u lo = *(const v2u*)vp, hi = *(const v2u*)(vp + 8);
                    v4u vu; vu.x = lo.x; vu.y = lo.y; vu.z = hi.x; vu.w = hi.y;
                    ot[dt] = __builtin_amdgcn_mfma_f32_32x32x16_bf16(__builtin_bit_cast(bf16x8, vu), pf, ot[dt], 0, 0, 0);
                }
            }
        }
    }
    const float inv = 1.f / ls; const size_t tok = (size_t)b * SEQ + (size_t)(i0 + r) * dil + rho;
    bf16* op = (bf16*)(F.ws + WS_OBG) + ((size_t)g * MP + tok) * 512 + hh * 128 + 4 * h;
#pragma unroll
    for (int dt = 0; dt < 4; ++dt)
#pragma unroll
        for (int g4 = 0; g4 < 4; ++g4) { v2u w; w.x = pk2(ot[dt][4 * g4] * inv, ot[dt][4 * g4 + 1] * inv); w.y = pk2(ot[dt][4 * g4 + 2] * inv, ot[dt][4 * g4 + 3] * inv); *(v2u*)(op + 32 * dt + 8 * g4) = w; }
    if (h == 0) *(f32x2*)((float*)(F.ws + WS_AST) + (((size_t)g * MP + tok) * 4 + hh) * 2) = (f32x2){mc, ls};
}

__device__ __forceinline__ void gdn_gate_rows(Frame& F0, int l) {
    RELANE(F0);
    const int lane = F.lane, gw = F.vcu * NWAVES + F.wave, NGW = F.G * NWAVES;
    const float* ORAW = (const float*)(F.ws + WS_ORAW); const bf16* PROJ = (const bf16*)(F.ws + WS_PROJ); bf16* OUTA = (bf16*)(F.ws + WS_OUTA);
    const float* gain = F.in[12] + (size_t)l * 128;
    for (int r = gw; r < MV; r += NGW) {
#pragma unroll
        for (int j = 0; j < 4; ++j) {
            const int c0 = 256 * j + 4 * lane; const f32x4 o = *(const f32x4*)(ORAW + (size_t)r * 1024 + c0);
            float ss = (o.x * o.x + o.y * o.y) + (o.z * o.z + o.w * o.w);
            ss += __shfl_xor(ss, 1); ss += __shfl_xor(ss, 2); ss += __shfl_xor(ss, 4); ss += __shfl_xor(ss, 8); ss += __shfl_xor(ss, 16);
            const float rstd = rsqrtf(ss * (1.f / 128.f) + EPS);
            const f32x4 g = *(const f32x4*)(gain + (c0 & 127)); const v2u zu = *(const v2u*)(PROJ + (size_t)r * NIN + PC_ZA + c0);
            const float z0 = bf_lo(zu.x), z1 = bf_hi(zu.x), z2 = bf_lo(zu.y), z3 = bf_hi(zu.y);
            v2u w; w.x = pk2(o.x * rstd * g.x * silu(z0), o.y * rstd * g.y * silu(z1)); w.y = pk2(o.z * rstd * g.z * silu(z2), o.w * rstd * g.w * silu(z3));
            *(v2u*)(OUTA + (size_t)r * 1024 + c0) = w;
        }
        if (r < MP) {
            const int c0 = 8 * lane, hh = lane >> 4; const float* ast = (const float*)(F.ws + WS_AST); const bf16* obg = (const bf16*)(F.ws + WS_OBG);
            f32x2 sg[3]; float M = -1e30f;
#pragma unroll
            for (int g = 0; g < 3; ++g) { sg[g] = *(const f32x2*)(ast + (((size_t)g * MP + r) * 4 + hh) * 2); M = fmaxf(M, sg[g].x); }
            float wg[3], den = 0.f;
#pragma unroll
            for (int g = 0; g < 3; ++g) { wg[g] = __builtin_amdgcn_exp2f(sg[g].x - M) * sg[g].y; den += wg[g]; }
            const float inv = 1.f / den; float o[8];
#pragma unroll
            for (int e = 0; e < 8; ++e) o[e] = 0.f;
#pragma unroll
            for (int g = 0; g < 3; ++g) { float x[8]; unpack8(*(const v4u*)(obg + ((size_t)g * MP + r) * 512 + c0), x); const float w = wg[g] * inv;
#pragma unroll
                for (int e = 0; e < 8; ++e) o[e] += w * x[e]; }
            *(v4u*)((bf16*)(F.ws + WS_OUTB) + (size_t)r * 512 + c0) = pack8(o);
        }
    }
}

constexpr int N_PHASES = 1 + 10 * DEPTH;
__global__ void __launch_bounds__(NWAVES * 64, 2) fwd(Args args) {
    extern __shared__ __attribute__((aligned(16))) unsigned char lds_raw[];
    Frame F;
    F.lds = (LAS unsigned char*)lds_raw;
    F.tid = threadIdx.x; F.lane = F.tid & 63; F.wave = __builtin_amdgcn_readfirstlane(F.tid >> 6);
    F.G = gridDim.x; { const int bx = blockIdx.x; F.vcu = (F.G % 8 == 0) ? (bx % 8) * (F.G / 8) + bx / 8 : bx; }
    F.in = args.in; F.out = args.out; F.ws = args.ws;
    volatile LAS unsigned* MISC = (volatile LAS unsigned*)(F.lds + MISC_OFF);
    for (int u = F.tid; u < (LDS_BYTES - LDSCTL_OFF) / 4; u += NWAVES * 64) ((LAS unsigned*)(F.lds + LDSCTL_OFF))[u] = 0u;
    __syncthreads();
#if MK_ONE_LAUNCH
    XcdBarrier bar = xcd_barrier_post((unsigned*)(F.ws + WS_CTL) + CW_BAR, MISC + 8);
#define GRID_BAR() xcd_barrier(bar)
#else
    (void)MISC;
#define GRID_BAR() do {} while (0)
#endif
    const int lo = args.ph_lo, hi = args.ph_hi;
#ifndef PHMASK
#define PHMASK 0x7ff
#endif
#define IN(k) (lo <= (k) && (k) < hi)
#define EN(j) ((PHMASK >> (j)) & 1)
#ifndef REPMASK
#define REPMASK 0
#endif
#define REPEAT(j) for (int rep_ = 0; rep_ < 1 + ((REPMASK >> (j)) & 1); ++rep_)
#define REPBAR() do { if (rep_) GRID_BAR(); } while (0)
#define SEAM(k) do { if (IN(k) && IN((k) + 1)) GRID_BAR(); } while (0)
    const int gw = F.vcu * NWAVES + F.wave, NGW = F.G * NWAVES;
    bf16* const H = (bf16*)(F.ws + WS_H); bf16* const PROJ = (bf16*)(F.ws + WS_PROJ);

    if (EN(0) && IN(0)) REPEAT(0) { REPBAR();
        LAS float* scr = (LAS float*)(F.lds + F.wave * 16384);
        for (int it = gw; it < 2 * IT_LAYER; it += NGW) { const int l = it >= IT_LAYER ? 1 : 0; weight_item(F, l, it - l * IT_LAYER, scr); }
#pragma unroll
        for (int gi = 0; gi < 3; ++gi) {
            const int win = 128 << (2 * gi); const size_t per = (size_t)win * 256  , keep = (size_t)(win - DS) * 256, total = (size_t)DEPTH * DB * per;
            const f32x4* src = (const f32x4*)F.in[2 + gi]; f32x4* dst = (f32x4*)(F.out + (gi == 0 ? O_SW1 : gi == 1 ? O_SW2 : O_SW3));
            for (size_t i = (size_t)blockIdx.x * 512 + F.tid; i < total; i += (size_t)F.G * 512) { const size_t rem = i % per; if (rem < keep) dst[i] = src[i + DS * 256]; }
        }
        __syncthreads();
        stage_wba(F, 0);
        thin_rows(F, F.in[0], F.in[1], nullptr, nullptr, nullptr, F.in[21], true, 0);
        __syncthreads();
    }
    SEAM(0);
#pragma unroll 1
    for (int l = 0; l < DEPTH; ++l) {
        const int pb = 1 + 10 * l;
        unsigned char* wl = F.ws + WS_W + (size_t)l * WL_BYTES;
        if (EN(1) && IN(pb + 0)) REPEAT(1) { REPBAR();
            pg8::Gemm g{H, (const bf16*)(wl + WO_IN), D, D, D, 0}; pg8::StaticOrder S; S.init(MT, NIN, F.G, (int)blockIdx.x);
            EpiStore E{PROJ, NIN, PC_GATE / 256};
            pg8::gemm_phase<EpiStore, pg8::StaticOrder>(F.lds, g, S, E);
        }
        SEAM(pb + 0);
        if (EN(2) && IN(pb + 1)) REPEAT(2) { REPBAR(); prep_rows(F, l); for (int it = gw; it < VT_ITEMS; it += NGW) vt_item(F, it); }
        SEAM(pb + 1);
        if (EN(3) && IN(pb + 2)) REPEAT(3) { REPBAR();
            { pg8::Gemm g{(const bf16*)(F.ws + WS_POOLED), (const bf16*)(wl + WO_POOL), 1024, 256, 256, 512}; pg8::StaticOrder S; S.init(MT, 1024, F.G, (int)blockIdx.x);
              EpiStore E{(bf16*)(F.ws + WS_OC), 1024, 1 << 30};
              pg8::gemm_phase<EpiStore, pg8::StaticOrder>(F.lds, g, S, E); }
            for (int it = gw; it < DB * HA * 32; it += NGW) { const int s = it & 31, bh = it >> 5, b = bh >> 3, h = bh & 7;
                gdn_scan_item(F, MP + DS * b, DS, h, s, F.in[5] + (size_t)((l * DB + b) * HA + h) * 16384, F.out + O_SGDN + (size_t)((l * DB + b) * HA + h) * 16384); }
            if (F.wave < 4) {
                for (int it = F.vcu * 4 + F.wave; it < BATCH * HA * 32; it += F.G * 4) gdn_scan_prompt(F, l, it);
            } else {
                for (int it = F.vcu * 4 + (F.wave - 4); it < ATT_UNITS; it += F.G * 4) attn_unit(F, it);
                for (int it = F.vcu * 4 + (F.wave - 4); it < MS * 4; it += F.G * 4) attn_item<true>(F, l, MP + (it >> 2), it & 3);
            }
        }
        SEAM(pb + 2);
        if (EN(4) && IN(pb + 3)) REPEAT(4) { REPBAR(); gdn_gate_rows(F, l); }
        SEAM(pb + 3);
        if (EN(5) && IN(pb + 4)) REPEAT(5) { REPBAR();
            pg8::StaticOrder S; S.init(MT, D, F.G, (int)blockIdx.x); bf16* MG = (bf16*)(F.ws + WS_MERGED);
            { pg8::Gemm g{(const bf16*)(F.ws + WS_OUTA), (const bf16*)(wl + WO_BRA), 1024, 1024, 1024, 0}; EpiMerge<false> E{MG, PROJ + PC_GATE}; pg8::gemm_phase<EpiMerge<false>, pg8::StaticOrder>(F.lds, g, S, E); }
            { pg8::Gemm g{(const bf16*)(F.ws + WS_OUTB), (const bf16*)(wl + WO_BRB), 512, 512, 512, 0}; EpiMerge<true> E{MG, PROJ + PC_GATE + 2048}; pg8::gemm_phase<EpiMerge<true>, pg8::StaticOrder>(F.lds, g, S, E); }
            { pg8::Gemm g{(const bf16*)(F.ws + WS_OC), (const bf16*)(wl + WO_BRC), 1024, 1024, 1024, 0}; EpiMerge<true> E{MG, PROJ + PC_GATE + 4096}; pg8::gemm_phase<EpiMerge<true>, pg8::StaticOrder>(F.lds, g, S, E); }
        }
        SEAM(pb + 4);
        if (EN(6) && IN(pb + 5)) REPEAT(6) { REPBAR();
            pg8::Gemm g{(const bf16*)(F.ws + WS_MERGED), (const bf16*)(wl + WO_OUT), D, D, D, 0}; pg8::StaticOrder S; S.init(MT, D, F.G, (int)blockIdx.x);
            EpiStore E{(bf16*)(F.ws + WS_Y), D, 1 << 30};
            pg8::gemm_phase<EpiStore, pg8::StaticOrder>(F.lds, g, S, E);
        }
        SEAM(pb + 5);
        if (EN(7) && IN(pb + 6)) REPEAT(7) { REPBAR();
            const float* xa = l == 0 ? F.in[0] : (const float*)(F.ws + WS_X2); const float* xb = l == 0 ? F.in[1] : (const float*)(F.ws + WS_X2) + (size_t)MP * D;
            thin_rows(F, xa, xb, (const bf16*)(F.ws + WS_Y), F.in[22] + (size_t)l * D, (float*)(F.ws + WS_X1), F.in[23] + (size_t)l * D, false, 0);
        }
        SEAM(pb + 6);
        if (EN(8) && IN(pb + 7)) REPEAT(8) { REPBAR();
            pg8::Gemm g{H, (const bf16*)(wl + WO_GU), D, D, D, 0}; pg8::StaticOrder S; S.init(MT, 2 * DFF, F.G, (int)blockIdx.x);
            EpiSwiglu E{(bf16*)(F.ws + WS_ACT)};
            pg8::gemm_phase<EpiSwiglu, pg8::StaticOrder>(F.lds, g, S, E);
        }
        SEAM(pb + 7);
        if (EN(9) && IN(pb + 8)) REPEAT(9) { REPBAR();
            pg8::Gemm g{(const bf16*)(F.ws + WS_ACT), (const bf16*)(wl + WO_DOWN), DFF, DFF, DFF, 0}; pg8::StaticOrder S; S.init(MT, D, F.G, (int)blockIdx.x);
            EpiStore E{(bf16*)(F.ws + WS_Y), D, 1 << 30};
            pg8::gemm_phase<EpiStore, pg8::StaticOrder>(F.lds, g, S, E);
        }
        SEAM(pb + 8);
        if (EN(10) && IN(pb + 9)) REPEAT(10) { REPBAR();
            const float* x1 = (const float*)(F.ws + WS_X1);
            if (l + 1 < DEPTH) { stage_wba(F, l + 1);
                thin_rows(F, x1, x1 + (size_t)MP * D, (const bf16*)(F.ws + WS_Y), F.in[24] + (size_t)l * D, (float*)(F.ws + WS_X2), F.in[21] + (size_t)(l + 1) * D, true, l + 1); __syncthreads(); }
            else thin_rows(F, x1, x1 + (size_t)MP * D, (const bf16*)(F.ws + WS_Y), F.in[24] + (size_t)l * D, F.out + O_YP, nullptr, false, 0);
        }
        SEAM(pb + 9);
    }
#undef IN
#undef SEAM
}

extern "C" void kernel_launch(void* const* d_in, const int* in_sizes, int n_in, void* d_out, int out_size, void* d_ws, size_t ws_size, hipStream_t stream) {
    static int grid = 0;
    if (grid == 0) {
        if (n_in != 25 || (size_t)out_size != O_END || ws_size < WS_END) { fprintf(stderr, "kernel_launch: unexpected sizes n_in %d out %d ws %zu\n", n_in, out_size, ws_size); grid = -1; return; }
        int dev = 0, cus = 0, per_cu = 0;
        if (hipGetDevice(&dev) != hipSuccess || hipDeviceGetAttribute(&cus, hipDeviceAttributeMultiprocessorCount, dev) != hipSuccess) { grid = -1; return; }
        if (hipFuncSetAttribute((const void*)fwd, hipFuncAttributeMaxDynamicSharedMemorySize, LDS_BYTES) != hipSuccess) { fprintf(stderr, "kernel_launch: hipFuncSetAttribute failed\n"); grid = -1; return; }
        if (hipOccupancyMaxActiveBlocksPerMultiprocessor(&per_cu, (const void*)fwd, NWAVES * 64, LDS_BYTES) != hipSuccess || per_cu < 1) fprintf(stderr, "kernel_launch: occupancy query says %d\n", per_cu);
        (void)hipGetLastError();
        grid = cus;
    }
    if (grid < 0) return;
    if (hipMemsetAsync((char*)d_ws + WS_CTL, 0, CTL_BYTES, stream) != hipSuccess) return;
    Args a{};
    for (int i = 0; i < 25; ++i) a.in[i] = (const float*)d_in[i];
    a.out = (float*)d_out; a.ws = (unsigned char*)d_ws;
#if MK_ONE_LAUNCH
    a.ph_lo = 0; a.ph_hi = N_PHASES;
    hipLaunchKernelGGL(fwd, dim3(grid), dim3(NWAVES * 64), LDS_BYTES, stream, a);
#else
    for (int p = 0; p < N_PHASES; ++p) { a.ph_lo = p; a.ph_hi = p + 1; hipLaunchKernelGGL(fwd, dim3(grid), dim3(NWAVES * 64), LDS_BYTES, stream, a); }
#endif
}
```

Baseline: 4.520 ms.

## Split sample attention, add skinny sample GEMMs, and overlap cache copy and weight prep

Several ideas are bundled. Sample-token attention is split into per-group, per-half items whose partial results are combined through the softmax-stat merge. The sample rows (128) are taken out of the 256-tile merge, out-projection and down GEMMs and handled by dedicated skinny MFMA routines, which avoids padding the M dimension to a full 256 tile. The window-cache copy and next-layer weight prep move from phase 0 into an LDS-atomic work queue that runs after the attention/scan phase, filling idle time there. Kernel argument pointers are also reloaded from the constant address space to relieve register pressure. The risks are extra partial-result traffic, skinny GEMMs that use LDS reductions, and load imbalance in the side queue.

```diff
diff --git a/kernel.hip b/kernel.hip
--- a/kernel.hip
+++ b/kernel.hip
@@ -7,6 +7,8 @@
 #endif
 
 #define GAS __attribute__((address_space(1)))
+#define CAS __attribute__((address_space(4)))
+typedef const float* cfp_t;
 #define LAS __attribute__((address_space(3)))
 typedef unsigned short bf16;
 typedef unsigned v4u __attribute__((ext_vector_type(4)));
@@ -58,8 +60,8 @@
 constexpr size_t WS_ACT = WS_X2 + (size_t)MT * D * 4;
 constexpr size_t WS_VT = WS_ACT + (size_t)MT * DFF * 2;
 constexpr size_t WS_OBG = WS_VT + (size_t)BATCH * 3 * 4 * 128 * 2048 * 2;
-constexpr size_t WS_AST = WS_OBG + (size_t)3 * MP * 512 * 2;
-constexpr size_t WS_END = WS_AST + (size_t)3 * MP * 4 * 8;
+constexpr size_t WS_AST = WS_OBG + (size_t)6 * MV * 512 * 2;
+constexpr size_t WS_END = WS_AST + (size_t)6 * MV * 4 * 8;
 static_assert(WS_END < 2000000000ull, "workspace");
 
 namespace pg8 {
@@ -272,10 +274,12 @@
 struct Frame {
     LAS unsigned char* lds;
     int tid, lane, wave, vcu, G;
-    const float* const* in; float* out; unsigned char* ws;
+    const CAS cfp_t* in; float* out; unsigned char* ws;
 };
 
 __device__ __forceinline__ int launder(int x) { asm volatile("" : "+v"(x)); return x; }
+template <class T> __device__ __forceinline__ T* launder_p(T* p) { asm volatile("" : "+s"(p)); return p; }
+__device__ __forceinline__ const CAS cfp_t* launder_k(const CAS cfp_t* p) { asm volatile("" : "+s"(p)); return p; }
 #define RELANE(F0) Frame F = F0; F.lane = launder(F0.lane); F.tid = launder(F0.tid)
 
 struct EpiStore {
@@ -604,76 +608,6 @@
     for (int i = 0; i < 8; ++i) Sout[(size_t)(8 * kg + i) * 128 + 4 * s + dvl] = S[i];
 }
 
-template <bool SAMP>
-__device__ __forceinline__ void attn_item(Frame& F0, int l, int r, int hh) {
-    RELANE(F0);
-    const int lane = F.lane; const bf16* PROJ = (const bf16*)(F.ws + WS_PROJ);
-    const int b = SAMP ? (r - MP) / DS : r / SEQ, t = SAMP ? (r - MP) % DS : r % SEQ;
-    float sc[3][3];
-#pragma unroll
-    for (int g = 0; g < 3; ++g) {
-        const int dil = 1 << (2 * g), win = 128 * dil;
-        const bf16* qp = PROJ + (size_t)r * NIN + PC_QB + g * 512 + hh * 128;
-        const float* cache = F.in[2 + g] + (size_t)(l * DB + b) * win * 1024;
-#pragma unroll
-        for (int rd = 0; rd < 3; ++rd) {
-            const int jj = lane + 64 * rd; bool valid = jj <= 128; const bf16* kp16 = nullptr; const float* kp32 = nullptr;
-            if (!SAMP) { valid = valid && (t - jj * dil >= 0); if (valid) kp16 = PROJ + (size_t)(r - jj * dil) * NIN + PC_KB + g * 512 + hh * 128; }
-            else if (valid) { const int idx = win + t - jj * dil; if (idx >= win) kp16 = PROJ + (size_t)(MP + DS * b + idx - win) * NIN + PC_KB + g * 512 + hh * 128; else kp32 = cache + (size_t)idx * 1024 + hh * 128; }
-            float s = 0.f;
-            if (valid) {
-                if (kp16) {
-#pragma unroll 4
-                    for (int c = 0; c < 16; ++c) { float q8[8], k8[8]; unpack8(*(const v4u*)(qp + 8 * c), q8); unpack8(*(const v4u*)(kp16 + 8 * c), k8);
-#pragma unroll
-                        for (int i = 0; i < 8; ++i) s += q8[i] * k8[i]; }
-                } else {
-#pragma unroll 4
-                    for (int c = 0; c < 16; ++c) { float q8[8]; unpack8(*(const v4u*)(qp + 8 * c), q8); const f32x4 k0 = *(const f32x4*)(kp32 + 8 * c), k1 = *(const f32x4*)(kp32 + 8 * c + 4);
-                        s += q8[0] * k0.x + q8[1] * k0.y + q8[2] * k0.z + q8[3] * k0.w + q8[4] * k1.x + q8[5] * k1.y + q8[6] * k1.z + q8[7] * k1.w; }
-                }
-            }
-            sc[g][rd] = valid ? s * 0.08838834764831845f : -INFINITY;
-        }
-    }
-    float mx = -INFINITY;
-#pragma unroll
-    for (int g = 0; g < 3; ++g)
-#pragma unroll
-        for (int rd = 0; rd < 3; ++rd) mx = fmaxf(mx, sc[g][rd]);
-    mx = wave_max(mx);
-    float ls = 0.f;
-#pragma unroll
-    for (int g = 0; g < 3; ++g)
-#pragma unroll
-        for (int rd = 0; rd < 3; ++rd) { sc[g][rd] = __expf(sc[g][rd] - mx); ls += sc[g][rd]; }
-    ls = wave_sum(ls);
-    float a0 = 0.f, a1 = 0.f;
-#pragma unroll
-    for (int g = 0; g < 3; ++g) {
-        const int dil = 1 << (2 * g), win = 128 * dil;
-        const float* cache = F.in[2 + g] + (size_t)(l * DB + b) * win * 1024;
-#pragma unroll
-        for (int rd = 0; rd < 3; ++rd) {
-            const int njl = rd < 2 ? 64 : 1;
-#pragma unroll 4
-            for (int jl = 0; jl < njl; ++jl) {
-                const int jj = jl + 64 * rd;
-                const float pj = __builtin_bit_cast(float, __builtin_amdgcn_readlane(__builtin_bit_cast(int, sc[g][rd]), jl));
-                float v0, v1;
-                if (!SAMP) { int kr = r - jj * dil; if (t - jj * dil < 0) kr = r; const unsigned u = *(const unsigned*)(PROJ + (size_t)kr * NIN + PC_VB + g * 512 + hh * 128 + 2 * lane); v0 = bf_lo(u); v1 = bf_hi(u); }
-                else { const int idx = win + t - jj * dil;
-                    if (idx >= win) { const unsigned u = *(const unsigned*)(PROJ + (size_t)(MP + DS * b + idx - win) * NIN + PC_VB + g * 512 + hh * 128 + 2 * lane); v0 = bf_lo(u); v1 = bf_hi(u); }
-                    else { const f32x2 vv = *(const f32x2*)(cache + (size_t)idx * 1024 + 512 + hh * 128 + 2 * lane); v0 = vv.x; v1 = vv.y; } }
-                a0 += pj * v0; a1 += pj * v1;
-            }
-        }
-    }
-    const float inv = 1.f / ls;
-    *(unsigned*)((bf16*)(F.ws + WS_OUTB) + (size_t)r * 512 + hh * 128 + 2 * lane) = pk2(a0 * inv, a1 * inv);
-}
-
-
 constexpr int VT_PITCH = 144, VT_WAVE_LDS = 64 * VT_PITCH, VT_ITEMS = BATCH * 3 * 4 * 2 * 32;
 __device__ __forceinline__ void vt_item(Frame& F0, int item) {
     RELANE(F0);
@@ -761,12 +695,72 @@
         }
     }
     const float inv = 1.f / ls; const size_t tok = (size_t)b * SEQ + (size_t)(i0 + r) * dil + rho;
-    bf16* op = (bf16*)(F.ws + WS_OBG) + ((size_t)g * MP + tok) * 512 + hh * 128 + 4 * h;
+    bf16* op = (bf16*)(F.ws + WS_OBG) + ((size_t)g * MV + tok) * 512 + hh * 128 + 4 * h;
 #pragma unroll
     for (int dt = 0; dt < 4; ++dt)
 #pragma unroll
         for (int g4 = 0; g4 < 4; ++g4) { v2u w; w.x = pk2(ot[dt][4 * g4] * inv, ot[dt][4 * g4 + 1] * inv); w.y = pk2(ot[dt][4 * g4 + 2] * inv, ot[dt][4 * g4 + 3] * inv); *(v2u*)(op + 32 * dt + 8 * g4) = w; }
-    if (h == 0) *(f32x2*)((float*)(F.ws + WS_AST) + (((size_t)g * MP + tok) * 4 + hh) * 2) = (f32x2){mc, ls};
+    if (h == 0) *(f32x2*)((float*)(F.ws + WS_AST) + (((size_t)g * MV + tok) * 4 + hh) * 2) = (f32x2){mc, ls};
+}
+
+
+__device__ __forceinline__ void attn_sample_item(Frame& F0, int l, int item) {
+    RELANE(F0);
+    const int lane = F.lane, l16 = lane & 15;
+    const int half = item & 1, it2 = item >> 1, g = it2 % 3, bt = it2 / 3, t = bt & 3, b = bt >> 2, dil = 1 << (2 * g), win = 128 * dil, jlo = half ? 65 : 0, part = g + 3 * half;
+    const bf16* PROJ = (const bf16*)(F.ws + WS_PROJ);
+    const int row = MP + DS * b + t;
+    const float* cache = F.in[2 + g] + (size_t)(l * DB + b) * win * 1024 + 8 * lane;
+    const bf16* newk = PROJ + (size_t)(MP + DS * b) * NIN + PC_KB + g * 512 + 8 * lane;
+    float q[8]; unpack8(*(const v4u*)(PROJ + (size_t)row * NIN + PC_QB + g * 512 + 8 * lane), q);
+    const int n_new = (g == 0) ? t + 1 : 1;
+    const float c = 0.08838834764831845f * 1.4426950408889634f;
+    float sc[5];
+#pragma unroll
+    for (int jr = 0; jr < 5; ++jr) {
+        sc[jr] = -1e30f;
+        const int jn = jr < 4 ? 16 : 1;
+#pragma unroll 8
+        for (int jl = 0; jl < jn; ++jl) {
+            const int j = jlo + 16 * jr + jl; float k[8];
+            if (j > 128) continue;
+            if (j < n_new) unpack8(*(const v4u*)(newk + (size_t)(t - j) * NIN), k);
+            else { const float* kp = cache + (size_t)(win + t - j * dil) * 1024; const f32x4 a = *(const f32x4*)kp, bq = *(const f32x4*)(kp + 4); k[0] = a.x; k[1] = a.y; k[2] = a.z; k[3] = a.w; k[4] = bq.x; k[5] = bq.y; k[6] = bq.z; k[7] = bq.w; }
+            float sv = (q[0] * k[0] + q[1] * k[1]) + (q[2] * k[2] + q[3] * k[3]) + (q[4] * k[4] + q[5] * k[5]) + (q[6] * k[6] + q[7] * k[7]);
+            sv = row16_sum(sv) * c;
+            sc[jr] = (l16 == jl) ? sv : sc[jr];
+        }
+    }
+    float mx = -1e30f;
+#pragma unroll
+    for (int jr = 0; jr < 5; ++jr) mx = fmaxf(mx, sc[jr]);
+    mx = fmaxf(mx, dpp_f<0xB1>(mx)); mx = fmaxf(mx, dpp_f<0x4E>(mx)); mx = fmaxf(mx, dpp_f<0x124>(mx)); mx = fmaxf(mx, dpp_f<0x128>(mx));
+    float ls = 0.f;
+#pragma unroll
+    for (int jr = 0; jr < 5; ++jr) { sc[jr] = __builtin_amdgcn_exp2f(sc[jr] - mx); ls += sc[jr]; }
+    ls = row16_sum(ls);
+    float o[8];
+#pragma unroll
+    for (int e = 0; e < 8; ++e) o[e] = 0.f;
+#pragma unroll
+    for (int jr = 0; jr < 5; ++jr) {
+        const int jn = jr < 4 ? 16 : 1;
+#pragma unroll 8
+        for (int jl = 0; jl < jn; ++jl) {
+            const int j = jlo + 16 * jr + jl; float vv[8];
+            if (j > 128) continue;
+            const float p = __shfl(sc[jr], (lane & 48) | jl);
+            if (j < n_new) unpack8(*(const v4u*)(newk + (size_t)(t - j) * NIN + (PC_VB - PC_KB)), vv);
+            else { const float* vp = cache + (size_t)(win + t - j * dil) * 1024 + 512; const f32x4 a = *(const f32x4*)vp, bq = *(const f32x4*)(vp + 4); vv[0] = a.x; vv[1] = a.y; vv[2] = a.z; vv[3] = a.w; vv[4] = bq.x; vv[5] = bq.y; vv[6] = bq.z; vv[7] = bq.w; }
+#pragma unroll
+            for (int e = 0; e < 8; ++e) o[e] += p * vv[e];
+        }
+    }
+    const float inv = 1.f / ls;
+#pragma unroll
+    for (int e = 0; e < 8; ++e) o[e] *= inv;
+    *(v4u*)((bf16*)(F.ws + WS_OBG) + ((size_t)part * MV + row) * 512 + 8 * lane) = pack8(o);
+    if (l16 == 0) *(f32x2*)((float*)(F.ws + WS_AST) + (((size_t)part * MV + row) * 4 + (lane >> 4)) * 2) = (f32x2){mx, ls};
 }
 
 __device__ __forceinline__ void gdn_gate_rows(Frame& F0, int l) {
@@ -786,23 +780,104 @@
             v2u w; w.x = pk2(o.x * rstd * g.x * silu(z0), o.y * rstd * g.y * silu(z1)); w.y = pk2(o.z * rstd * g.z * silu(z2), o.w * rstd * g.w * silu(z3));
             *(v2u*)(OUTA + (size_t)r * 1024 + c0) = w;
         }
-        if (r < MP) {
+        {
             const int c0 = 8 * lane, hh = lane >> 4; const float* ast = (const float*)(F.ws + WS_AST); const bf16* obg = (const bf16*)(F.ws + WS_OBG);
-            f32x2 sg[3]; float M = -1e30f;
-#pragma unroll
-            for (int g = 0; g < 3; ++g) { sg[g] = *(const f32x2*)(ast + (((size_t)g * MP + r) * 4 + hh) * 2); M = fmaxf(M, sg[g].x); }
-            float wg[3], den = 0.f;
-#pragma unroll
-            for (int g = 0; g < 3; ++g) { wg[g] = __builtin_amdgcn_exp2f(sg[g].x - M) * sg[g].y; den += wg[g]; }
+            const int np = r < MP ? 3 : 6;
+            f32x2 sg[6]; float M = -1e30f;
+#pragma unroll
+            for (int g = 0; g < 6; ++g) { sg[g] = (f32x2){-1e30f, 0.f}; if (g < np) sg[g] = *(const f32x2*)(ast + (((size_t)g * MV + r) * 4 + hh) * 2); M = fmaxf(M, sg[g].x); }
+            float wg[6], den = 0.f;
+#pragma unroll
+            for (int g = 0; g < 6; ++g) { wg[g] = __builtin_amdgcn_exp2f(sg[g].x - M) * sg[g].y; den += wg[g]; }
             const float inv = 1.f / den; float o[8];
 #pragma unroll
             for (int e = 0; e < 8; ++e) o[e] = 0.f;
 #pragma unroll
-            for (int g = 0; g < 3; ++g) { float x[8]; unpack8(*(const v4u*)(obg + ((size_t)g * MP + r) * 512 + c0), x); const float w = wg[g] * inv;
+            for (int g = 0; g < 6; ++g) if (g < np) { float x[8]; unpack8(*(const v4u*)(obg + ((size_t)g * MV + r) * 512 + c0), x); const float w = wg[g] * inv;
 #pragma unroll
                 for (int e = 0; e < 8; ++e) o[e] += w * x[e]; }
             *(v4u*)((bf16*)(F.ws + WS_OUTB) + (size_t)r * 512 + c0) = pack8(o);
         }
+    }
+}
+
+
+constexpr int CP_PER_B = 31 + 127 + 511, CP_NSUB = DB * CP_PER_B;
+__device__ __forceinline__ void side_queue(Frame& F0, int l, volatile LAS unsigned* qctr) {
+    RELANE(F0);
+    const int lane = F.lane;
+    const int cper = (CP_NSUB + F.G - 1) / F.G, c0 = (int)blockIdx.x * cper, ncp = max(0, min(CP_NSUB, c0 + cper) - c0);
+    const int wper = (l + 1 < DEPTH) ? (IT_LAYER + F.G - 1) / F.G : 0, w0 = (int)blockIdx.x * wper, nw = max(0, min(IT_LAYER, w0 + wper) - w0);
+    LAS float* scr = (LAS float*)(F.lds + (F.wave < 4 ? F.wave * SCAN_WAVE_LDS : 4 * SCAN_WAVE_LDS + (F.wave - 4) * 8448));
+    for (;;) {
+        unsigned q = 0; if (lane == 0) q = __hip_atomic_fetch_add((LAS unsigned*)qctr, 1u, __ATOMIC_RELAXED, __HIP_MEMORY_SCOPE_WORKGROUP);
+        q = (unsigned)__builtin_amdgcn_readfirstlane((int)q);
+        if ((int)q >= ncp + nw) break;
+        if ((int)q < ncp) {
+            const int c = c0 + (int)q, b = c / CP_PER_B, rc = c % CP_PER_B; const int gi = rc < 31 ? 0 : rc < 158 ? 1 : 2, k = rc - (gi == 0 ? 0 : gi == 1 ? 31 : 158), win = 128 << (2 * gi);
+            const f32x4* src = (const f32x4*)(F.in[2 + gi] + ((size_t)(l * DB + b) * win + DS + 4 * k) * 1024) + lane;
+            f32x4* dst = (f32x4*)(F.out + (gi == 0 ? O_SW1 : gi == 1 ? O_SW2 : O_SW3) + ((size_t)(l * DB + b) * win + 4 * k) * 1024) + lane;
+            f32x4 v[16];
+#pragma unroll
+            for (int i = 0; i < 16; ++i) v[i] = __builtin_nontemporal_load(src + 64 * i);
+#pragma unroll
+            for (int i = 0; i < 16; ++i) __builtin_nontemporal_store(v[i], dst + 64 * i);
+        } else weight_item(F, l + 1, w0 + (int)q - ncp, scr);
+    }
+}
+
+
+__device__ __forceinline__ f32x16 skinny_kloop(const bf16* ap, const bf16* bp, int nks, f32x16 acc) {
+#pragma unroll 4
+    for (int ks = 0; ks < nks; ++ks) acc = __builtin_amdgcn_mfma_f32_32x32x16_bf16(*(const bf16x8*)(ap + 16 * ks), *(const bf16x8*)(bp + 16 * ks), acc, 0, 0, 0);
+    return acc;
+}
+__device__ __forceinline__ f32x2 skinny_reduce(Frame& F, const f32x16& acc) {
+    LAS float* P = (LAS float*)F.lds; const int r = F.lane & 31, h = F.lane >> 5;
+    __syncthreads();
+#pragma unroll
+    for (int i = 0; i < 16; ++i) P[(F.wave * 32 + (i & 3) + 8 * (i >> 2) + 4 * h) * 33 + r] = acc[i];
+    __syncthreads();
+    const int row = F.tid >> 4, col = 2 * (F.tid & 15); f32x2 o = {0.f, 0.f};
+#pragma unroll
+    for (int w = 0; w < 8; ++w) { o.x += P[(w * 32 + row) * 33 + col]; o.y += P[(w * 32 + row) * 33 + col + 1]; }
+    return o;
+}
+__device__ __forceinline__ void skinny_store(Frame& F0, const bf16* A, int lda, const bf16* Bt, int K, bf16* O) {
+    RELANE(F0);
+    const int r = F.lane & 31, h = F.lane >> 5, kw = K / 8;
+    for (int unit = blockIdx.x; unit < 256; unit += F.G) {
+        const int mt = unit >> 6, nt = unit & 63;
+        f32x16 acc;
+#pragma unroll
+        for (int i = 0; i < 16; ++i) acc[i] = 0.f;
+        acc = skinny_kloop(A + (size_t)(MP + 32 * mt + r) * lda + F.wave * kw + 8 * h, Bt + (size_t)(32 * nt + r) * K + F.wave * kw + 8 * h, kw / 16, acc);
+        const f32x2 o = skinny_reduce(F, acc);
+        *(unsigned*)(O + (size_t)(MP + 32 * mt + (F.tid >> 4)) * D + 32 * nt + 2 * (F.tid & 15)) = pk2(o.x, o.y);
+    }
+}
+__device__ __forceinline__ void skinny_merge(Frame& F0, const unsigned char* wl) {
+    RELANE(F0);
+    const int r = F.lane & 31, h = F.lane >> 5; const bf16* PROJ = (const bf16*)(F.ws + WS_PROJ);
+    for (int unit = blockIdx.x; unit < 256; unit += F.G) {
+        const int mt = unit >> 6, nt = unit & 63;
+        f32x16 tot;
+#pragma unroll
+        for (int i = 0; i < 16; ++i) tot[i] = 0.f;
+#pragma unroll
+        for (int br = 0; br < 3; ++br) {
+            const int K = br == 1 ? 512 : 1024, kw = K / 8;
+            const bf16* A = (const bf16*)(F.ws + (br == 0 ? WS_OUTA : br == 1 ? WS_OUTB : WS_OC)); const bf16* Bt = (const bf16*)(wl + (br == 0 ? WO_BRA : br == 1 ? WO_BRB : WO_BRC));
+            f32x16 acc;
+#pragma unroll
+            for (int i = 0; i < 16; ++i) acc[i] = 0.f;
+            acc = skinny_kloop(A + (size_t)(MP + 32 * mt + r) * K + F.wave * kw + 8 * h, Bt + (size_t)(32 * nt + r) * K + F.wave * kw + 8 * h, kw / 16, acc);
+            const bf16* gp = PROJ + (size_t)(MP + 32 * mt + 4 * h) * NIN + PC_GATE + br * 2048 + 32 * nt + r;
+#pragma unroll
+            for (int i = 0; i < 16; ++i) tot[i] += acc[i] * bf1(gp[(size_t)((i & 3) + 8 * (i >> 2)) * NIN]);
+        }
+        const f32x2 o = skinny_reduce(F, tot);
+        *(unsigned*)((bf16*)(F.ws + WS_MERGED) + (size_t)(MP + 32 * mt + (F.tid >> 4)) * D + 32 * nt + 2 * (F.tid & 15)) = pk2(o.x, o.y);
     }
 }
 
@@ -813,7 +888,8 @@
     F.lds = (LAS unsigned char*)lds_raw;
     F.tid = threadIdx.x; F.lane = F.tid & 63; F.wave = __builtin_amdgcn_readfirstlane(F.tid >> 6);
     F.G = gridDim.x; { const int bx = blockIdx.x; F.vcu = (F.G % 8 == 0) ? (bx % 8) * (F.G / 8) + bx / 8 : bx; }
-    F.in = args.in; F.out = args.out; F.ws = args.ws;
+    const CAS Args* const ap = (const CAS Args*)__builtin_amdgcn_kernarg_segment_ptr();
+    F.in = ap->in; F.out = args.out; F.ws = args.ws;
     volatile LAS unsigned* MISC = (volatile LAS unsigned*)(F.lds + MISC_OFF);
     for (int u = F.tid; u < (LDS_BYTES - LDSCTL_OFF) / 4; u += NWAVES * 64) ((LAS unsigned*)(F.lds + LDSCTL_OFF))[u] = 0u;
     __syncthreads();
@@ -821,7 +897,6 @@
     XcdBarrier bar = xcd_barrier_post((unsigned*)(F.ws + WS_CTL) + CW_BAR, MISC + 8);
 #define GRID_BAR() xcd_barrier(bar)
 #else
-    (void)MISC;
 #define GRID_BAR() do {} while (0)
 #endif
     const int lo = args.ph_lo, hi = args.ph_hi;
@@ -833,21 +908,19 @@
 #ifndef REPMASK
 #define REPMASK 0
 #endif
+#ifndef SUBREP
+#define SUBREP 0
+#endif
+#define SUBR(j) for (int sr_ = 0; sr_ < 1 + ((SUBREP >> (j)) & 1); ++sr_)
 #define REPEAT(j) for (int rep_ = 0; rep_ < 1 + ((REPMASK >> (j)) & 1); ++rep_)
-#define REPBAR() do { if (rep_) GRID_BAR(); } while (0)
+#define REPBAR() do { if (rep_) GRID_BAR(); F.ws = launder_p(args.ws); F.out = launder_p(args.out); F.in = launder_k(ap->in); } while (0)
 #define SEAM(k) do { if (IN(k) && IN((k) + 1)) GRID_BAR(); } while (0)
     const int gw = F.vcu * NWAVES + F.wave, NGW = F.G * NWAVES;
     bf16* const H = (bf16*)(F.ws + WS_H); bf16* const PROJ = (bf16*)(F.ws + WS_PROJ);
 
     if (EN(0) && IN(0)) REPEAT(0) { REPBAR();
         LAS float* scr = (LAS float*)(F.lds + F.wave * 16384);
-        for (int it = gw; it < 2 * IT_LAYER; it += NGW) { const int l = it >= IT_LAYER ? 1 : 0; weight_item(F, l, it - l * IT_LAYER, scr); }
-#pragma unroll
-        for (int gi = 0; gi < 3; ++gi) {
-            const int win = 128 << (2 * gi); const size_t per = (size_t)win * 256  , keep = (size_t)(win - DS) * 256, total = (size_t)DEPTH * DB * per;
-            const f32x4* src = (const f32x4*)F.in[2 + gi]; f32x4* dst = (f32x4*)(F.out + (gi == 0 ? O_SW1 : gi == 1 ? O_SW2 : O_SW3));
-            for (size_t i = (size_t)blockIdx.x * 512 + F.tid; i < total; i += (size_t)F.G * 512) { const size_t rem = i % per; if (rem < keep) dst[i] = src[i + DS * 256]; }
-        }
+        for (int it = gw; it < IT_LAYER; it += NGW) weight_item(F, 0, it, scr);
         __syncthreads();
         stage_wba(F, 0);
         thin_rows(F, F.in[0], F.in[1], nullptr, nullptr, nullptr, F.in[21], true, 0);
@@ -867,32 +940,36 @@
         if (EN(2) && IN(pb + 1)) REPEAT(2) { REPBAR(); prep_rows(F, l); for (int it = gw; it < VT_ITEMS; it += NGW) vt_item(F, it); }
         SEAM(pb + 1);
         if (EN(3) && IN(pb + 2)) REPEAT(3) { REPBAR();
+            if (F.tid == 0) MISC[16] = 0u;
             { pg8::Gemm g{(const bf16*)(F.ws + WS_POOLED), (const bf16*)(wl + WO_POOL), 1024, 256, 256, 512}; pg8::StaticOrder S; S.init(MT, 1024, F.G, (int)blockIdx.x);
               EpiStore E{(bf16*)(F.ws + WS_OC), 1024, 1 << 30};
               pg8::gemm_phase<EpiStore, pg8::StaticOrder>(F.lds, g, S, E); }
-            for (int it = gw; it < DB * HA * 32; it += NGW) { const int s = it & 31, bh = it >> 5, b = bh >> 3, h = bh & 7;
+            SUBR(3) for (int it = gw; it < DB * HA * 32; it += NGW) { const int s = it & 31, bh = it >> 5, b = bh >> 3, h = bh & 7;
                 gdn_scan_item(F, MP + DS * b, DS, h, s, F.in[5] + (size_t)((l * DB + b) * HA + h) * 16384, F.out + O_SGDN + (size_t)((l * DB + b) * HA + h) * 16384); }
             if (F.wave < 4) {
-                for (int it = F.vcu * 4 + F.wave; it < BATCH * HA * 32; it += F.G * 4) gdn_scan_prompt(F, l, it);
+                SUBR(0) for (int it = F.vcu * 4 + F.wave; it < BATCH * HA * 32; it += F.G * 4) gdn_scan_prompt(F, l, it);
             } else {
-                for (int it = F.vcu * 4 + (F.wave - 4); it < ATT_UNITS; it += F.G * 4) attn_unit(F, it);
-                for (int it = F.vcu * 4 + (F.wave - 4); it < MS * 4; it += F.G * 4) attn_item<true>(F, l, MP + (it >> 2), it & 3);
+                SUBR(1) for (int it = F.vcu * 4 + (F.wave - 4); it < ATT_UNITS; it += F.G * 4) attn_unit(F, it);
+                SUBR(2) for (int it = F.vcu * 4 + (F.wave - 4); it < MS * 6; it += F.G * 4) attn_sample_item(F, l, it);
             }
+            side_queue(F, l, MISC + 16);
         }
         SEAM(pb + 2);
         if (EN(4) && IN(pb + 3)) REPEAT(4) { REPBAR(); gdn_gate_rows(F, l); }
         SEAM(pb + 3);
         if (EN(5) && IN(pb + 4)) REPEAT(5) { REPBAR();
-            pg8::StaticOrder S; S.init(MT, D, F.G, (int)blockIdx.x); bf16* MG = (bf16*)(F.ws + WS_MERGED);
+            pg8::StaticOrder S; S.init(MP, D, F.G, (int)blockIdx.x); bf16* MG = (bf16*)(F.ws + WS_MERGED);
             { pg8::Gemm g{(const bf16*)(F.ws + WS_OUTA), (const bf16*)(wl + WO_BRA), 1024, 1024, 1024, 0}; EpiMerge<false> E{MG, PROJ + PC_GATE}; pg8::gemm_phase<EpiMerge<false>, pg8::StaticOrder>(F.lds, g, S, E); }
             { pg8::Gemm g{(const bf16*)(F.ws + WS_OUTB), (const bf16*)(wl + WO_BRB), 512, 512, 512, 0}; EpiMerge<true> E{MG, PROJ + PC_GATE + 2048}; pg8::gemm_phase<EpiMerge<true>, pg8::StaticOrder>(F.lds, g, S, E); }
             { pg8::Gemm g{(const bf16*)(F.ws + WS_OC), (const bf16*)(wl + WO_BRC), 1024, 1024, 1024, 0}; EpiMerge<true> E{MG, PROJ + PC_GATE + 4096}; pg8::gemm_phase<EpiMerge<true>, pg8::StaticOrder>(F.lds, g, S, E); }
+            skinny_merge(F, wl);
         }
         SEAM(pb + 4);
         if (EN(6) && IN(pb + 5)) REPEAT(6) { REPBAR();
-            pg8::Gemm g{(const bf16*)(F.ws + WS_MERGED), (const bf16*)(wl + WO_OUT), D, D, D, 0}; pg8::StaticOrder S; S.init(MT, D, F.G, (int)blockIdx.x);
+            pg8::Gemm g{(const bf16*)(F.ws + WS_MERGED), (const bf16*)(wl + WO_OUT), D, D, D, 0}; pg8::StaticOrder S; S.init(MP, D, F.G, (int)blockIdx.x);
             EpiStore E{(bf16*)(F.ws + WS_Y), D, 1 << 30};
             pg8::gemm_phase<EpiStore, pg8::StaticOrder>(F.lds, g, S, E);
+            skinny_store(F, (const bf16*)(F.ws + WS_MERGED), D, (const bf16*)(wl + WO_OUT), D, (bf16*)(F.ws + WS_Y));
         }
         SEAM(pb + 5);
         if (EN(7) && IN(pb + 6)) REPEAT(7) { REPBAR();
@@ -907,9 +984,10 @@
         }
         SEAM(pb + 7);
         if (EN(9) && IN(pb + 8)) REPEAT(9) { REPBAR();
-            pg8::Gemm g{(const bf16*)(F.ws + WS_ACT), (const bf16*)(wl + WO_DOWN), DFF, DFF, DFF, 0}; pg8::StaticOrder S; S.init(MT, D, F.G, (int)blockIdx.x);
+            pg8::Gemm g{(const bf16*)(F.ws + WS_ACT), (const bf16*)(wl + WO_DOWN), DFF, DFF, DFF, 0}; pg8::StaticOrder S; S.init(MP, D, F.G, (int)blockIdx.x);
             EpiStore E{(bf16*)(F.ws + WS_Y), D, 1 << 30};
             pg8::gemm_phase<EpiStore, pg8::StaticOrder>(F.lds, g, S, E);
+            skinny_store(F, (const bf16*)(F.ws + WS_ACT), DFF, (const bf16*)(wl + WO_DOWN), DFF, (bf16*)(F.ws + WS_Y));
         }
         SEAM(pb + 8);
         if (EN(10) && IN(pb + 9)) REPEAT(10) { REPBAR();
```

New measurement: 4.199 ms. 7.1% less time.
